# Optimization experiments

Measured on AMD Instinct MI355X. Metric: run time of the kernel, lower is better.

## Reference

```python
"""One inference step of a hybrid decoder trunk (parallel head groups: S5 diagonal SSM + HGRN2 gated linear recurrence, dense SwiGLU FFN).

Inputs:
  x_prompt      (BATCH, SEQ, D_MODEL)       new sequences, positions 0..SEQ-1
  x_sample      (DEC_BATCH, DEC_SEQ, D_MODEL) new tokens of running sequences at positions PAST_LEN..PAST_LEN+DEC_SEQ-1
  state_s5_re   (DEPTH, DEC_BATCH, S5_GROUPS, S5_STATE)  real part of S5 complex state
  state_s5_im   (DEPTH, DEC_BATCH, S5_GROUPS, S5_STATE)  imaginary part of S5 complex state
  state_hgrn    (DEPTH, DEC_BATCH, HG_HEADS, HG_HEAD_DIM, HG_HEAD_DIM)  HGRN2 matrix state
  + weights (leading DEPTH axis where per-layer; lb_param shared across layers)
Output tuple:
  (y_prompt (BATCH, SEQ, D_MODEL), y_sample (DEC_BATCH, DEC_SEQ, D_MODEL),
   s5_re_prompt (DEPTH, BATCH, S5_GROUPS, S5_STATE), s5_im_prompt (same), hgrn_prompt (DEPTH, BATCH, HG_HEADS, HG_HEAD_DIM, HG_HEAD_DIM),
   s5_re_sample (DEPTH, DEC_BATCH, S5_GROUPS, S5_STATE), s5_im_sample (same), hgrn_sample (DEPTH, DEC_BATCH, HG_HEADS, HG_HEAD_DIM, HG_HEAD_DIM))
"""
import math
import jax, jax.numpy as jnp
from jax import lax

D_MODEL = 1024
BATCH = 8
SEQ = 2048
DEPTH = 1
DEC_BATCH = 128
DEC_SEQ = 8

MIX_WIDTH = D_MODEL
S5_WIDTH = MIX_WIDTH // 2
S5_GROUP = 16
S5_GROUPS = S5_WIDTH // S5_GROUP
S5_STATE = 64
HG_WIDTH = MIX_WIDTH - S5_WIDTH
HG_HEAD_DIM = 128
HG_HEADS = HG_WIDTH // HG_HEAD_DIM
HG_CHUNK = 64
IN_COLS = S5_WIDTH + 4 * HG_WIDTH
D_FF = ((-(-8 * D_MODEL // 3) + 255) // 256) * 256
EPS = 1e-6
DT_MIN = 1e-3
DT_MAX = 1e-1


def rmsnorm(x, g):
    xf = x.astype(jnp.float32)
    r = xf * lax.rsqrt(jnp.mean(xf * xf, axis=-1, keepdims=True) + EPS)
    return (r * g.astype(jnp.float32)).astype(x.dtype)


def s5_discretize(a_re, a_im, log_dt, b_re, b_im):
    """Zero-order hold: Abar = exp(A dt), Bbar = (Abar - 1)/A * B (complex, as re/im pairs)."""
    f32 = jnp.float32
    a_re = a_re.astype(f32); a_im = a_im.astype(f32)
    dt = jnp.exp(log_dt.astype(f32))[:, None]
    mag = jnp.exp(a_re * dt)
    ab_re = mag * jnp.cos(a_im * dt)
    ab_im = mag * jnp.sin(a_im * dt)
    den = a_re * a_re + a_im * a_im
    nr = ab_re - 1.0
    ni = ab_im
    f_re = (nr * a_re + ni * a_im) / den
    f_im = (ni * a_re - nr * a_im) / den
    b_re = b_re.astype(f32); b_im = b_im.astype(f32)
    bb_re = f_re[..., None] * b_re - f_im[..., None] * b_im
    bb_im = f_re[..., None] * b_im + f_im[..., None] * b_re
    return ab_re, ab_im, bb_re, bb_im


def s5_combine(e1, e2):
    a1r, a1i, b1r, b1i = e1
    a2r, a2i, b2r, b2i = e2
    return (a2r * a1r - a2i * a1i,
            a2r * a1i + a2i * a1r,
            a2r * b1r - a2i * b1i + b2r,
            a2r * b1i + a2i * b1r + b2i)


def s5_mixer(u, h0_re, h0_im, a_re, a_im, log_dt, b_re, b_im, c_re, c_im, d_skip, w_glu):
    """u: (B, T, S5_WIDTH); h0: (B, G, N). Returns GLU output and final complex state."""
    f32 = jnp.float32
    B_, T, _ = u.shape
    ab_re, ab_im, bb_re, bb_im = s5_discretize(a_re, a_im, log_dt, b_re, b_im)
    uf = u.astype(f32)
    ug = uf.reshape(B_, T, S5_GROUPS, S5_GROUP)
    bu_re = jnp.einsum('btgc,gnc->btgn', ug, bb_re)
    bu_im = jnp.einsum('btgc,gnc->btgn', ug, bb_im)
    h0_re = h0_re.astype(f32); h0_im = h0_im.astype(f32)
    bu_re = bu_re.at[:, 0].add(ab_re * h0_re - ab_im * h0_im)
    bu_im = bu_im.at[:, 0].add(ab_re * h0_im + ab_im * h0_re)
    a_r = jnp.broadcast_to(ab_re, bu_re.shape)
    a_i = jnp.broadcast_to(ab_im, bu_im.shape)
    _, _, h_re, h_im = lax.associative_scan(s5_combine, (a_r, a_i, bu_re, bu_im), axis=1)
    y = (jnp.einsum('btgn,gcn->btgc', h_re, c_re.astype(f32))
         - jnp.einsum('btgn,gcn->btgc', h_im, c_im.astype(f32)))
    y = y.reshape(B_, T, S5_WIDTH) + d_skip.astype(f32) * uf
    g = jax.nn.gelu(y)
    out = g * jax.nn.sigmoid(g @ w_glu.astype(f32))
    return out.astype(u.dtype), h_re[:, -1], h_im[:, -1]


def hgrn2_mixer(q, fz, iv, og, lb, s0, g_norm):
    """q, fz, iv, og: (B, T, HG_WIDTH); lb: (HG_WIDTH,); s0: (B, H, dk, dv).
    f = lb + (1-lb) sigmoid(fz); S_t = diag(f_t) S_{t-1} + (1-f_t) outer i_t; o_t = S_t^T q_t."""
    f32 = jnp.float32
    B_, T, _ = q.shape
    f = lb + (1.0 - lb) * jax.nn.sigmoid(fz.astype(f32))
    log_f = jnp.log(f)
    k = 1.0 - f
    chunk = math.gcd(HG_CHUNK, T)
    n_chunks = T // chunk

    def to_chunks(t):
        t = t.astype(f32).reshape(B_, n_chunks, chunk, HG_HEADS, HG_HEAD_DIM)
        return t.transpose(1, 0, 3, 2, 4)

    qc, kc, vc, lc = (to_chunks(t) for t in (q, k, iv, log_f))
    causal = jnp.tril(jnp.ones((chunk, chunk), dtype=bool))[:, :, None]

    def step(S, xs):
        qb, kb, vb, lfb = xs
        G = jnp.cumsum(lfb, axis=-2)
        diff = G[..., :, None, :] - G[..., None, :, :]
        decay = jnp.where(causal, jnp.exp(jnp.where(causal, diff, 0.0)), 0.0)
        att = jnp.einsum('bhtk,bhsk,bhtsk->bhts', qb, kb, decay)
        o = (jnp.einsum('bhts,bhsv->bhtv', att, vb)
             + jnp.einsum('bhtk,bhkv->bhtv', qb * jnp.exp(G), S))
        g_last = G[..., -1:, :]
        S_new = (jnp.exp(g_last[..., 0, :])[..., None] * S
                 + jnp.einsum('bhsk,bhsv->bhkv', kb * jnp.exp(g_last - G), vb))
        return S_new, o

    S_last, o = lax.scan(step, s0.astype(f32), (qc, kc, vc, lc))
    o = o.transpose(1, 0, 3, 2, 4).reshape(B_, T, HG_HEADS, HG_HEAD_DIM)
    o = o * lax.rsqrt(jnp.mean(o * o, axis=-1, keepdims=True) + EPS) * g_norm.astype(f32)
    gate = jax.nn.silu(og.astype(f32)).reshape(B_, T, HG_HEADS, HG_HEAD_DIM)
    o = (o * gate).reshape(B_, T, HG_WIDTH)
    return o.astype(q.dtype), S_last


def trunk(x, st_re, st_im, st_hg, lb_param, norm_mix, w_in, s5_a_re, s5_a_im, s5_log_dt,
          s5_b_re, s5_b_im, s5_c_re, s5_c_im, s5_d, s5_w_glu, hg_norm, w_out,
          norm_ffn, w_gate, w_up, w_down, norm_final):
    lb_all = jnp.cumsum(jax.nn.softmax(lb_param.astype(jnp.float32), axis=0), axis=0)
    new_re, new_im, new_hg = [], [], []
    for l in range(DEPTH):
        h = rmsnorm(x, norm_mix[l])
        proj = h @ w_in[l]
        u = proj[..., :S5_WIDTH]
        q = proj[..., S5_WIDTH:S5_WIDTH + HG_WIDTH]
        fz = proj[..., S5_WIDTH + HG_WIDTH:S5_WIDTH + 2 * HG_WIDTH]
        iv = proj[..., S5_WIDTH + 2 * HG_WIDTH:S5_WIDTH + 3 * HG_WIDTH]
        og = proj[..., S5_WIDTH + 3 * HG_WIDTH:]
        y5, h_re, h_im = s5_mixer(u, st_re[l], st_im[l], s5_a_re[l], s5_a_im[l], s5_log_dt[l],
                                  s5_b_re[l], s5_b_im[l], s5_c_re[l], s5_c_im[l], s5_d[l], s5_w_glu[l])
        yh, S_hg = hgrn2_mixer(q, fz, iv, og, lb_all[l], st_hg[l], hg_norm[l])
        x = x + jnp.concatenate([y5, yh], axis=-1) @ w_out[l]
        h2 = rmsnorm(x, norm_ffn[l])
        x = x + (jax.nn.silu(h2 @ w_gate[l]) * (h2 @ w_up[l])) @ w_down[l]
        new_re.append(h_re); new_im.append(h_im); new_hg.append(S_hg)
    y = rmsnorm(x, norm_final)
    return y, jnp.stack(new_re), jnp.stack(new_im), jnp.stack(new_hg)


def setup_inputs(seed: int = 0) -> dict:
    key = jax.random.key(seed)
    ks = jax.random.split(key, 32)
    f32 = jnp.float32
    nrm = lambda k, s, sc: jax.random.normal(k, s, f32) * sc
    n_idx = jnp.arange(S5_STATE, dtype=f32)
    a_re = -0.5 * jnp.exp(nrm(ks[5], (DEPTH, S5_GROUPS, S5_STATE), 0.02))
    a_im = jnp.pi * n_idx + nrm(ks[6], (DEPTH, S5_GROUPS, S5_STATE), 0.01)
    log_dt = jax.random.uniform(ks[7], (DEPTH, S5_GROUPS), f32, math.log(DT_MIN), math.log(DT_MAX))
    return {
        "x_prompt": nrm(ks[0], (BATCH, SEQ, D_MODEL), 1.0),
        "x_sample": nrm(ks[1], (DEC_BATCH, DEC_SEQ, D_MODEL), 1.0),
        "state_s5_re": nrm(ks[2], (DEPTH, DEC_BATCH, S5_GROUPS, S5_STATE), 0.5),
        "state_s5_im": nrm(ks[3], (DEPTH, DEC_BATCH, S5_GROUPS, S5_STATE), 0.5),
        "state_hgrn": nrm(ks[4], (DEPTH, DEC_BATCH, HG_HEADS, HG_HEAD_DIM, HG_HEAD_DIM), 0.5),
        "lb_param": nrm(ks[8], (DEPTH + 1, HG_WIDTH), 0.5),
        "norm_mix": 1.0 + nrm(ks[9], (DEPTH, D_MODEL), 0.02),
        "w_in": nrm(ks[10], (DEPTH, D_MODEL, IN_COLS), D_MODEL ** -0.5),
        "s5_a_re": a_re,
        "s5_a_im": a_im,
        "s5_log_dt": log_dt,
        "s5_b_re": nrm(ks[11], (DEPTH, S5_GROUPS, S5_STATE, S5_GROUP), (2 * S5_GROUP) ** -0.5),
        "s5_b_im": nrm(ks[12], (DEPTH, S5_GROUPS, S5_STATE, S5_GROUP), (2 * S5_GROUP) ** -0.5),
        "s5_c_re": nrm(ks[13], (DEPTH, S5_GROUPS, S5_GROUP, S5_STATE), (2 * S5_STATE) ** -0.5),
        "s5_c_im": nrm(ks[14], (DEPTH, S5_GROUPS, S5_GROUP, S5_STATE), (2 * S5_STATE) ** -0.5),
        "s5_d": nrm(ks[15], (DEPTH, S5_WIDTH), 1.0),
        "s5_w_glu": nrm(ks[16], (DEPTH, S5_WIDTH, S5_WIDTH), S5_WIDTH ** -0.5),
        "hg_norm": 1.0 + nrm(ks[17], (DEPTH, HG_HEAD_DIM), 0.02),
        "w_out": nrm(ks[18], (DEPTH, MIX_WIDTH, D_MODEL), MIX_WIDTH ** -0.5),
        "norm_ffn": 1.0 + nrm(ks[19], (DEPTH, D_MODEL), 0.02),
        "w_gate": nrm(ks[20], (DEPTH, D_MODEL, D_FF), D_MODEL ** -0.5),
        "w_up": nrm(ks[21], (DEPTH, D_MODEL, D_FF), D_MODEL ** -0.5),
        "w_down": nrm(ks[22], (DEPTH, D_FF, D_MODEL), D_FF ** -0.5),
        "norm_final": 1.0 + nrm(ks[23], (D_MODEL,), 0.02),
    }


def reference(x_prompt, x_sample, state_s5_re, state_s5_im, state_hgrn, lb_param, norm_mix, w_in,
              s5_a_re, s5_a_im, s5_log_dt, s5_b_re, s5_b_im, s5_c_re, s5_c_im, s5_d, s5_w_glu,
              hg_norm, w_out, norm_ffn, w_gate, w_up, w_down, norm_final):
    f32 = jnp.float32
    bp = x_prompt.shape[0]
    zero_re = jnp.zeros((DEPTH, bp, S5_GROUPS, S5_STATE), f32)
    zero_hg = jnp.zeros((DEPTH, bp, HG_HEADS, HG_HEAD_DIM, HG_HEAD_DIM), f32)
    y_prompt, p_re, p_im, p_hg = trunk(
        x_prompt, zero_re, zero_re, zero_hg, lb_param, norm_mix, w_in, s5_a_re, s5_a_im, s5_log_dt,
        s5_b_re, s5_b_im, s5_c_re, s5_c_im, s5_d, s5_w_glu, hg_norm, w_out,
        norm_ffn, w_gate, w_up, w_down, norm_final)
    y_sample, s_re, s_im, s_hg = trunk(
        x_sample, state_s5_re, state_s5_im, state_hgrn, lb_param, norm_mix, w_in, s5_a_re, s5_a_im,
        s5_log_dt, s5_b_re, s5_b_im, s5_c_re, s5_c_im, s5_d, s5_w_glu, hg_norm, w_out,
        norm_ffn, w_gate, w_up, w_down, norm_final)
    return (y_prompt, y_sample, p_re, p_im, p_hg, s_re, s_im, s_hg)
```

## Files before the change

### kernel.hip

```cpp
#include <hip/hip_runtime.h>
#include <hip/hip_cooperative_groups.h>
#include <cstdio>
#include <cstdint>
namespace cg = cooperative_groups;
#define MK_N_LAUNCHES 1
namespace pg8 {
#define PG8_LAS __attribute__((address_space(3)))
typedef unsigned short bf16_t;
typedef short bf16x8 __attribute__((ext_vector_type(8)));
typedef float f32x4 __attribute__((ext_vector_type(4)));
typedef unsigned u32x4 __attribute__((ext_vector_type(4)));
constexpr int BM = 256, BK = 64, HALF = 128, HTB = HALF * BK * 2  , STAGE_BYTES = 8 * HTB, NXCD = 8, WGM = 8;

__host__ __device__ __forceinline__ int lds_byte(int r, int c) { const int st = (r >> 4) * 2 + (c >> 5), rr = r & 15, cc = c & 31, ob = rr * 64 + cc * 2; return st * 1024 + (ob ^ (((ob >> 9) & 1) << 5)); }
__host__ __device__ __forceinline__ void stage_rc(int b, int& R, int& C) { const int st = b / 1024, sb = b % 1024, swz = sb ^ (((sb >> 9) & 1) << 5); R = (st >> 1) * 16 + swz / 64; C = (st & 1) * 32 + (swz % 64) / 2; }
__host__ __device__ __forceinline__ int perm32(int rho) { const int n = rho >> 4, i = rho & 15; return 8 * (i >> 2) + 4 * n + (i & 3); }

struct Unit { int pm, pn; };
struct Gemm { const bf16_t* A; const bf16_t* Bt; int M, N, K; };

struct StaticOrder {
    int nM, nN, nwg, G, c;
    __host__ __device__ void init(int M, int N, int G_, int c_) { nM = M / BM; nN = N / BM; nwg = nM * nN; G = G_; c = c_; }
    __host__ __device__ bool next(int i, Unit& u) const {
        const long L = (long)i * G + c; if (L >= nwg) return false;
        int wgid = (int)L; { const int q = nwg / NXCD, r = nwg % NXCD, xcd = wgid % NXCD, off = wgid / NXCD; wgid = (xcd < r ? xcd * (q + 1) : r * (q + 1) + (xcd - r) * q) + off; }
        const int nig = WGM * nN, gid = wgid / nig, fm = gid * WGM, gsz = (nM - fm) < WGM ? (nM - fm) : WGM;
        u.pm = fm + ((wgid % nig) % gsz); u.pn = (wgid % nig) / gsz; return true;
    }
    __device__ __forceinline__ void a_ready(const Unit&) const {}
    __device__ __forceinline__ void done(const Unit&) const {}
};

__device__ __forceinline__ unsigned cvt_pk_bf16(float lo, float hi) { unsigned r; asm volatile("v_cvt_pk_bf16_f32 %0, %1, %2" : "=v"(r) : "v"(lo), "v"(hi)); return r; }
template <class Epi, class Sched, bool ALIGN_EPI = false, bool SP2 = false>
__device__ __forceinline__ void gemm_phase(PG8_LAS unsigned char* lds, const Gemm g, const Sched& S, const Epi& E) {
    const int tid = threadIdx.x, wid = __builtin_amdgcn_readfirstlane(tid >> 6), lane = tid & 63, wr = wid >> 2, wc = wid & 3, fr = lane & 15, fq = lane >> 4;
    const int K = g.K, nt = K / BK;
    unsigned voffA[2], voffB[2];
#pragma unroll
    for (int i = 0; i < 2; ++i) { int R, C; stage_rc(tid * 16 + i * 8192, R, C); const int Rb = Epi::PERM ? ((R & ~31) + perm32(R & 31)) : R;
        voffA[i] = (unsigned)(R * K + C) * 2u; voffB[i] = (unsigned)(Rb * K + C) * 2u; }
    const size_t kstep = (size_t)(BK * 2);
    const size_t hstep = (size_t)HALF * K * 2;
    const size_t tstep = 2 * hstep;
    const unsigned ldsw = (unsigned)wid * 1024u;
    const int aoff = lds_byte(wr * 64 + fr, fq * 8), boff = lds_byte(wc * 32 + fr, fq * 8);
#define PG8_SA(b, h) (((b) * 2 + (h)) * HTB)
#define PG8_SB(b, h) ((4 + (b) * 2 + (h)) * HTB)
#define PG8_STAGE(bufoff, gbase, voff) do { _Pragma("unroll") for (int _i = 0; _i < 2; ++_i) \
        __builtin_amdgcn_global_load_lds((const unsigned*)((const char*)(gbase) + (voff)[_i]), (PG8_LAS unsigned*)(lds + (bufoff) + ldsw + _i * 8192), 16, 0, 0); } while (0)
#define PG8_LDA(dst, b, h) do { _Pragma("unroll") for (int m = 0; m < 4; ++m) _Pragma("unroll") for (int k = 0; k < 2; ++k) dst[m][k] = *(const PG8_LAS bf16x8*)(lds + PG8_SA(b, h) + aoff + m * 2048 + k * 1024); } while (0)
#define PG8_LDB(dst, b, h) do { _Pragma("unroll") for (int n = 0; n < 2; ++n) _Pragma("unroll") for (int k = 0; k < 2; ++k) dst[n][k] = *(const PG8_LAS bf16x8*)(lds + PG8_SB(b, h) + boff + n * 2048 + k * 1024); } while (0)
#define PG8_MMA(ai, bj, At, Bt) do { __builtin_amdgcn_s_setprio(1); _Pragma("unroll") for (int m = 0; m < 4; ++m) _Pragma("unroll") for (int n = 0; n < 2; ++n) _Pragma("unroll") for (int k = 0; k < 2; ++k) \
        acc[ai][bj][m][n] = __builtin_amdgcn_mfma_f32_16x16x32_bf16(Bt[n][k], At[m][k], acc[ai][bj][m][n], 0, 0, 0); __builtin_amdgcn_s_setprio(0); } while (0)
#define PG8_WAIT_V(n) asm volatile("s_waitcnt vmcnt(" #n ")" ::: "memory")
#define PG8_WAIT_L(n) asm volatile("s_waitcnt lgkmcnt(" #n ")" ::: "memory")
#define PG8_BAR __builtin_amdgcn_s_barrier()
#define PG8_SCHED __builtin_amdgcn_sched_barrier(0)
    Unit cur, nxt; int ui = 0;
    if (!S.next(0, cur)) return;
    f32x4 acc[2][2][4][2];
#pragma unroll
    for (int a = 0; a < 2; ++a)
#pragma unroll
        for (int b = 0; b < 2; ++b)
#pragma unroll
            for (int m = 0; m < 4; ++m)
#pragma unroll
                for (int n = 0; n < 2; ++n) acc[a][b][m][n] = (f32x4){0.f, 0.f, 0.f, 0.f};
    bf16x8 At[4][2], B0[2][2], B1[2][2];
    const char* cA = (const char*)g.A + (size_t)cur.pm * tstep; const char* cB = (const char*)g.Bt + (size_t)cur.pn * tstep;
    S.a_ready(cur);
    if constexpr (SP2) {
        PG8_STAGE(PG8_SB(0, 0), cB, voffB); PG8_STAGE(PG8_SB(0, 1), cB + hstep, voffB); PG8_STAGE(PG8_SA(0, 0), cA, voffA); PG8_STAGE(PG8_SA(0, 1), cA + hstep, voffA);
        if (wr == 1) PG8_BAR;
        PG8_WAIT_V(2); PG8_BAR;
        PG8_STAGE(PG8_SB(1, 0), cB + kstep, voffB); PG8_STAGE(PG8_SA(1, 0), cA + kstep, voffA); PG8_STAGE(PG8_SB(1, 1), cB + hstep + kstep, voffB);
        PG8_WAIT_V(6); PG8_BAR;
    } else {
        PG8_STAGE(PG8_SB(0, 0), cB, voffB); PG8_STAGE(PG8_SA(0, 0), cA, voffA); PG8_STAGE(PG8_SB(0, 1), cB + hstep, voffB); PG8_STAGE(PG8_SA(0, 1), cA + hstep, voffA);
        if (wr == 1) PG8_BAR;
        PG8_WAIT_V(4); PG8_BAR;
        PG8_STAGE(PG8_SB(1, 0), cB + kstep, voffB); PG8_STAGE(PG8_SA(1, 0), cA + kstep, voffA); PG8_STAGE(PG8_SB(1, 1), cB + hstep + kstep, voffB);
        PG8_WAIT_V(6); PG8_BAR;
    }
    for (;;) {
        const bool has_next = S.next(ui + 1, nxt);
        const char* nA = has_next ? (const char*)g.A + (size_t)nxt.pm * tstep : cA; const char* nB = has_next ? (const char*)g.Bt + (size_t)nxt.pn * tstep : cB;
        for (int t = 0; t < nt; t += 2) {
            const bool last = (t == nt - 2);
            const char* a1 = cA + (size_t)(t + 1) * kstep;
            const char* a2 = last ? nA : cA + (size_t)(t + 2) * kstep; const char* b2 = last ? nB : cB + (size_t)(t + 2) * kstep;
            const char* a3 = a2 + kstep; const char* b3 = b2 + kstep;
            if (last && has_next) S.a_ready(nxt);
            if constexpr (SP2) {
            PG8_LDB(B0, 0, 0); PG8_LDB(B1, 0, 1); PG8_SCHED; PG8_LDA(At, 0, 0); PG8_STAGE(PG8_SA(1, 1), a1 + hstep, voffA);
            PG8_WAIT_V(8); PG8_WAIT_L(0); PG8_BAR; PG8_MMA(0, 0, At, B0); PG8_MMA(0, 1, At, B1); PG8_BAR; PG8_SCHED;
            PG8_LDA(At, 0, 1); PG8_STAGE(PG8_SB(0, 0), b2, voffB); PG8_STAGE(PG8_SB(0, 1), b2 + hstep, voffB); PG8_STAGE(PG8_SA(0, 0), a2, voffA);
            PG8_WAIT_V(8); PG8_WAIT_L(0); PG8_BAR; PG8_MMA(1, 0, At, B0); PG8_MMA(1, 1, At, B1); PG8_BAR; PG8_SCHED;
            PG8_LDB(B0, 1, 0); PG8_LDB(B1, 1, 1); PG8_SCHED; PG8_LDA(At, 1, 0); PG8_STAGE(PG8_SA(0, 1), a2 + hstep, voffA);
            PG8_WAIT_V(8); PG8_WAIT_L(0); PG8_BAR; PG8_MMA(0, 0, At, B0); PG8_MMA(0, 1, At, B1); PG8_BAR; PG8_SCHED;
            PG8_LDA(At, 1, 1); PG8_STAGE(PG8_SB(1, 0), b3, voffB); PG8_STAGE(PG8_SB(1, 1), b3 + hstep, voffB); PG8_STAGE(PG8_SA(1, 0), a3, voffA);
            PG8_WAIT_V(8); PG8_WAIT_L(0); PG8_BAR; PG8_MMA(1, 0, At, B0); PG8_MMA(1, 1, At, B1); PG8_BAR; PG8_SCHED;
            } else {
            PG8_LDB(B0, 0, 0); PG8_SCHED; PG8_LDA(At, 0, 0); PG8_STAGE(PG8_SA(1, 1), a1 + hstep, voffA);
            PG8_WAIT_L(8); PG8_BAR; PG8_WAIT_L(0); PG8_MMA(0, 0, At, B0); PG8_BAR; PG8_SCHED;
            PG8_LDB(B1, 0, 1); PG8_STAGE(PG8_SB(0, 0), b2, voffB);
            PG8_BAR; PG8_WAIT_L(0); PG8_MMA(0, 1, At, B1); PG8_BAR;
            PG8_LDA(At, 0, 1); PG8_STAGE(PG8_SA(0, 0), a2, voffA);
            PG8_BAR; PG8_WAIT_L(0); PG8_MMA(1, 0, At, B0); PG8_BAR; PG8_SCHED;
            PG8_STAGE(PG8_SB(0, 1), b2 + hstep, voffB);
            PG8_WAIT_V(6); PG8_BAR; PG8_MMA(1, 1, At, B1); PG8_BAR;
            PG8_LDB(B0, 1, 0); PG8_SCHED; PG8_LDA(At, 1, 0); PG8_STAGE(PG8_SA(0, 1), a2 + hstep, voffA);
            PG8_WAIT_L(8); PG8_BAR; PG8_WAIT_L(0); PG8_MMA(0, 0, At, B0); PG8_BAR; PG8_SCHED;
            PG8_LDB(B1, 1, 1); PG8_STAGE(PG8_SB(1, 0), b3, voffB);
            PG8_BAR; PG8_WAIT_L(0); PG8_MMA(0, 1, At, B1); PG8_BAR;
            PG8_LDA(At, 1, 1); PG8_STAGE(PG8_SA(1, 0), a3, voffA);
            PG8_BAR; PG8_WAIT_L(0); PG8_MMA(1, 0, At, B0); PG8_BAR; PG8_SCHED;
            PG8_STAGE(PG8_SB(1, 1), b3 + hstep, voffB);
            PG8_WAIT_V(6); PG8_BAR; PG8_MMA(1, 1, At, B1); PG8_BAR;
            }
        }
        if constexpr (ALIGN_EPI) { if (wr == 0) PG8_BAR; }
        if constexpr (!Epi::AFTER_DRAIN) { E(acc, cur, wr, wc, fr, fq); S.done(cur); }
        if (!has_next) break;
#pragma unroll
        for (int a = 0; a < 2; ++a)
#pragma unroll
            for (int b = 0; b < 2; ++b)
#pragma unroll
                for (int m = 0; m < 4; ++m)
#pragma unroll
                    for (int n = 0; n < 2; ++n) acc[a][b][m][n] = (f32x4){0.f, 0.f, 0.f, 0.f};
        cur = nxt; cA = nA; cB = nB; ++ui;
        if constexpr (ALIGN_EPI) { if (wr == 1) PG8_BAR; }
    }
    PG8_WAIT_V(0);
    if constexpr (!ALIGN_EPI) { if (wr == 0) PG8_BAR; }
    PG8_BAR;
    if constexpr (Epi::AFTER_DRAIN) { E.fused(acc, cur, wr, wc, fr, fq, lds, wid, lane); S.done(cur); }
#undef PG8_SA
#undef PG8_SB
#undef PG8_STAGE
#undef PG8_LDA
#undef PG8_LDB
#undef PG8_MMA
#undef PG8_WAIT_V
#undef PG8_WAIT_L
#undef PG8_BAR
#undef PG8_SCHED
}
}

#ifndef S5_SIMPLE
#define S5_SIMPLE 0
#endif
#ifndef HG_SIMPLE
#define HG_SIMPLE 0
#endif
#ifndef REP0
#define REP0 1
#define REP1 1
#define REP2 1
#define REP3 1
#define REP4 1
#define REP6 1
#endif
#ifndef MK_N_LAUNCHES
#define MK_N_LAUNCHES 1
#endif
constexpr int DM = 1024, PB_B = 8, PB_T = 2048, SB_B = 128, SB_T = 8;
constexpr int MP = PB_B * PB_T, MS = SB_B * SB_T, MTOK = MP + MS;
constexpr int S5W = 512, S5G = 32, S5C = 16, S5N = 64;
constexpr int HGW = 512, HD = 128, HH = 4;
constexpr int INC = 2560, DFF = 2816;
constexpr float EPS = 1e-6f;
constexpr int NPH = 10;
constexpr size_t O_Y = 0, O_PRE = (size_t)MTOK * DM, O_PIM = O_PRE + 16384, O_PHG = O_PIM + 16384, O_SRE = O_PHG + 524288, O_SIM = O_SRE + 262144, O_SHG = O_SIM + 262144;
constexpr size_t MiB = 1u << 20;
constexpr size_t WS_CTL = 0, WS_WIN = 2 * MiB, WS_WGLU = 7 * MiB, WS_WOUT = 8 * MiB, WS_WGU = 10 * MiB, WS_WD = 21 * MiB;
constexpr size_t WS_XN = 27 * MiB, WS_PB = 61 * MiB, WS_FZ = 129 * MiB, WS_ACT = 61 * MiB, WS_GY = 163 * MiB, WS_OH = 180 * MiB, WS_MIX = 197 * MiB, WS_END = 231 * MiB;
constexpr int PBW = 2048;
constexpr int LDS_BYTES = 147456;
constexpr int NWAVES = 8;

#define GAS __attribute__((address_space(1)))
#define LAS __attribute__((address_space(3)))
typedef unsigned short bf16;
typedef unsigned v4u __attribute__((ext_vector_type(4)));
typedef unsigned v2u __attribute__((ext_vector_type(2)));
typedef float f32x4 __attribute__((ext_vector_type(4)));
#define LDS_WAIT() asm volatile("s_waitcnt lgkmcnt(0)" ::: "memory")
__device__ __forceinline__ unsigned f2bf(float f) { unsigned u = __builtin_bit_cast(unsigned, f); return (u + 0x7fffu + ((u >> 16) & 1u)) >> 16; }
__device__ __forceinline__ unsigned pk2(float lo, float hi) { return f2bf(lo) | (f2bf(hi) << 16); }
__device__ __forceinline__ float bf2f(unsigned short h) { return __builtin_bit_cast(float, (unsigned)h << 16); }
__device__ __forceinline__ float bflo(unsigned w) { return __builtin_bit_cast(float, w << 16); }
__device__ __forceinline__ float bfhi(unsigned w) { return __builtin_bit_cast(float, w & 0xffff0000u); }
__device__ __forceinline__ float sigmoidf_(float x) { return 1.0f / (1.0f + __expf(-x)); }
__device__ __forceinline__ float siluf_(float x) { return x / (1.0f + __expf(-x)); }
__device__ __forceinline__ float gelu_tanh(float x) { const float z = 1.5957691216057308f * (x + 0.044715f * x * x * x); return x / (1.0f + __expf(-z)); }
__device__ __forceinline__ float wave_sum(float v) {
#pragma unroll
    for (int o = 1; o < 64; o <<= 1) v += __shfl_xor(v, o);
    return v;
}

struct Args { const float* in[24]; float* out; unsigned char* ws; int ph_lo, ph_hi; };

struct Frame {
    LAS unsigned char* lds;
    int tid, lane, wave, G, bid;
    const float* in[24];
    float* out; unsigned char* ws;
};
__device__ __forceinline__ const float* xrow(const Frame& F, int m) { return m < MP ? F.in[0] + (size_t)m * DM : F.in[1] + (size_t)(m - MP) * DM; }

__device__ __forceinline__ void transpose_item(const float* W, int ldw, bf16* WT, int K, int k0, int sn0, int dn0, LAS float* scr, int lane) {
#pragma unroll 8
    for (int i = 0; i < 32; ++i) { const int kk = 2 * i + (lane >> 5); scr[kk * 33 + (lane & 31)] = W[(size_t)(k0 + kk) * ldw + sn0 + (lane & 31)]; }
    LDS_WAIT(); asm volatile("" ::: "memory");
    const int c = lane & 7;
#pragma unroll
    for (int j = 0; j < 4; ++j) { const int n = (lane >> 3) + 8 * j; const LAS float* s = scr + (8 * c) * 33 + n;
        v4u o; o.x = pk2(s[0 * 33], s[1 * 33]); o.y = pk2(s[2 * 33], s[3 * 33]); o.z = pk2(s[4 * 33], s[5 * 33]); o.w = pk2(s[6 * 33], s[7 * 33]);
        *(GAS v4u*)(WT + (size_t)(dn0 + n) * K + k0 + 8 * c) = o; }
    LDS_WAIT(); asm volatile("" ::: "memory");
}
__device__ __forceinline__ void rms_row_bf16(const float* xr_, const float* gain, bf16* orow, int lane) {
    const GAS f32x4* xr = (const GAS f32x4*)xr_ + lane;
    f32x4 v[4]; float s = 0.f;
#pragma unroll
    for (int j = 0; j < 4; ++j) { v[j] = xr[64 * j]; s += (v[j].x * v[j].x + v[j].y * v[j].y) + (v[j].z * v[j].z + v[j].w * v[j].w); }
    const float rstd = 1.0f / sqrtf(wave_sum(s) * (1.0f / DM) + EPS);
    GAS v2u* o8 = (GAS v2u*)orow + lane;
#pragma unroll
    for (int j = 0; j < 4; ++j) { const f32x4 g = ((const GAS f32x4*)gain)[lane + 64 * j]; v2u w; w.x = pk2(v[j].x * rstd * g.x, v[j].y * rstd * g.y); w.y = pk2(v[j].z * rstd * g.z, v[j].w * rstd * g.w); o8[64 * j] = w; }
}

__device__ __forceinline__ void p0_prologue(Frame& F) {
    LAS float* scr = (LAS float*)(F.lds + F.wave * 16384);
    const int gw = F.bid * NWAVES + F.wave, NGW = F.G * NWAVES;
    bf16* WinT = (bf16*)(F.ws + WS_WIN); bf16* WgluT = (bf16*)(F.ws + WS_WGLU); bf16* WoutT = (bf16*)(F.ws + WS_WOUT); bf16* WguT = (bf16*)(F.ws + WS_WGU); bf16* WdT = (bf16*)(F.ws + WS_WD);
    constexpr int I_IN = (DM / 64) * (INC / 32), I_GLU = (S5W / 64) * (S5W / 32), I_OUT = (DM / 64) * (DM / 32), I_G = (DM / 64) * (DFF / 32), I_D = (DFF / 64) * (DM / 32);
    constexpr int NITEMS = I_IN + I_GLU + I_OUT + 2 * I_G + I_D;
    for (int it = gw; it < NITEMS; it += NGW) {
        int r = it;
        if (r < I_IN) { const int nblk = INC / 32, kb = r / nblk, nb = r % nblk, sn0 = nb * 32; const int seg = sn0 / 512, off = sn0 % 512;
            const int dseg = seg == 0 ? 0 : seg == 1 ? 1 : seg == 2 ? 4 : seg == 3 ? 2 : 3;
            transpose_item(F.in[7], INC, WinT, DM, kb * 64, sn0, dseg * 512 + off, scr, F.lane); continue; } r -= I_IN;
        if (r < I_GLU) { const int nblk = S5W / 32, kb = r / nblk, nb = r % nblk; transpose_item(F.in[16], S5W, WgluT, S5W, kb * 64, nb * 32, nb * 32, scr, F.lane); continue; } r -= I_GLU;
        if (r < I_OUT) { const int nblk = DM / 32, kb = r / nblk, nb = r % nblk; transpose_item(F.in[18], DM, WoutT, DM, kb * 64, nb * 32, nb * 32, scr, F.lane); continue; } r -= I_OUT;
        if (r < I_G) { const int nblk = DFF / 32, kb = r / nblk, nb = r % nblk, sn0 = nb * 32; transpose_item(F.in[20], DFF, WguT, DM, kb * 64, sn0, 256 * (sn0 / 128) + (sn0 % 128), scr, F.lane); continue; } r -= I_G;
        if (r < I_G) { const int nblk = DFF / 32, kb = r / nblk, nb = r % nblk, sn0 = nb * 32; transpose_item(F.in[21], DFF, WguT, DM, kb * 64, sn0, 256 * (sn0 / 128) + 128 + (sn0 % 128), scr, F.lane); continue; } r -= I_G;
        { const int nblk = DM / 32, kb = r / nblk, nb = r % nblk; transpose_item(F.in[22], DM, WdT, DFF, kb * 64, nb * 32, nb * 32, scr, F.lane); }
    }
    bf16* XN = (bf16*)(F.ws + WS_XN);
    for (int m = gw; m < MTOK; m += NGW) rms_row_bf16(xrow(F, m), F.in[6], XN + (size_t)m * DM, F.lane);
}

using pg8::Unit; using pg8::u32x4; using pg8::cvt_pk_bf16; using pg8::BM; using pg8::HALF;
struct EpiIn {
    static constexpr bool PERM = true, AFTER_DRAIN = false;
    bf16* PB; float* FZ;
    __device__ __forceinline__ void operator()(const pg8::f32x4 (&acc)[2][2][4][2], const Unit& u, int wr, int wc, int fr, int fq) const {
        const int row0 = u.pm * BM + wr * 64 + fr;
        if (u.pn < 8) { const int col0 = u.pn * BM + wc * 32 + 8 * fq;
#pragma unroll
            for (int ai = 0; ai < 2; ++ai)
#pragma unroll
                for (int m = 0; m < 4; ++m) { bf16* rowp = PB + (size_t)(row0 + ai * HALF + m * 16) * PBW + col0;
#pragma unroll
                    for (int bj = 0; bj < 2; ++bj) { const pg8::f32x4 v0 = acc[ai][bj][m][0], v1 = acc[ai][bj][m][1]; u32x4 w; w.x = cvt_pk_bf16(v0[0], v0[1]); w.y = cvt_pk_bf16(v0[2], v0[3]); w.z = cvt_pk_bf16(v1[0], v1[1]); w.w = cvt_pk_bf16(v1[2], v1[3]);
                        *(u32x4*)(rowp + bj * HALF) = w; } }
        } else { const int col0 = (u.pn - 8) * BM + wc * 32 + 8 * fq;
#pragma unroll
            for (int ai = 0; ai < 2; ++ai)
#pragma unroll
                for (int m = 0; m < 4; ++m) { float* rowp = FZ + (size_t)(row0 + ai * HALF + m * 16) * 512 + col0;
#pragma unroll
                    for (int bj = 0; bj < 2; ++bj)
#pragma unroll
                        for (int n = 0; n < 2; ++n) *(pg8::f32x4*)(rowp + bj * HALF + 4 * n) = acc[ai][bj][m][n]; }
        }
    }
};
struct EpiGlu {
    static constexpr bool PERM = true, AFTER_DRAIN = false;
    const bf16* GY; bf16* MIX;
    __device__ __forceinline__ void operator()(const pg8::f32x4 (&acc)[2][2][4][2], const Unit& u, int wr, int wc, int fr, int fq) const {
        const int row0 = u.pm * BM + wr * 64 + fr, col0 = u.pn * BM + wc * 32 + 8 * fq;
#pragma unroll
        for (int ai = 0; ai < 2; ++ai)
#pragma unroll
            for (int m = 0; m < 4; ++m) { const size_t r = (size_t)(row0 + ai * HALF + m * 16);
#pragma unroll
                for (int bj = 0; bj < 2; ++bj) { const u32x4 g = *(const u32x4*)(GY + r * 512 + col0 + bj * HALF); const pg8::f32x4 v0 = acc[ai][bj][m][0], v1 = acc[ai][bj][m][1];
                    u32x4 w; w.x = cvt_pk_bf16(bflo(g.x) * sigmoidf_(v0[0]), bfhi(g.x) * sigmoidf_(v0[1])); w.y = cvt_pk_bf16(bflo(g.y) * sigmoidf_(v0[2]), bfhi(g.y) * sigmoidf_(v0[3]));
                    w.z = cvt_pk_bf16(bflo(g.z) * sigmoidf_(v1[0]), bfhi(g.z) * sigmoidf_(v1[1])); w.w = cvt_pk_bf16(bflo(g.w) * sigmoidf_(v1[2]), bfhi(g.w) * sigmoidf_(v1[3]));
                    *(u32x4*)(MIX + r * DM + col0 + bj * HALF) = w; } }
    }
};
struct EpiOut {
    static constexpr bool PERM = false, AFTER_DRAIN = false;
    const float* xp; const float* xs; float* Y;
    __device__ __forceinline__ void operator()(const pg8::f32x4 (&acc)[2][2][4][2], const Unit& u, int wr, int wc, int fr, int fq) const {
        const int row0 = u.pm * BM + wr * 64 + fr, col0 = u.pn * BM + wc * 32 + 4 * fq;
        const float* xb = (u.pm < MP / BM) ? xp : xs - (size_t)MP * DM;
#pragma unroll
        for (int ai = 0; ai < 2; ++ai)
#pragma unroll
            for (int m = 0; m < 4; ++m) { const size_t off = (size_t)(row0 + ai * HALF + m * 16) * DM + col0;
#pragma unroll
                for (int bj = 0; bj < 2; ++bj)
#pragma unroll
                    for (int n = 0; n < 2; ++n) { const pg8::f32x4 xv = *(const pg8::f32x4*)(xb + off + bj * HALF + n * 16); *(pg8::f32x4*)(Y + off + bj * HALF + n * 16) = xv + acc[ai][bj][m][n]; } }
    }
};
struct EpiAct {
    static constexpr bool PERM = true, AFTER_DRAIN = false;
    bf16* ACT;
    __device__ __forceinline__ void operator()(const pg8::f32x4 (&acc)[2][2][4][2], const Unit& u, int wr, int wc, int fr, int fq) const {
        const int row0 = u.pm * BM + wr * 64 + fr, col0 = u.pn * HALF + wc * 32 + 8 * fq;
#pragma unroll
        for (int ai = 0; ai < 2; ++ai)
#pragma unroll
            for (int m = 0; m < 4; ++m) { const pg8::f32x4 g0 = acc[ai][0][m][0], g1 = acc[ai][0][m][1], u0 = acc[ai][1][m][0], u1 = acc[ai][1][m][1];
                u32x4 w; w.x = cvt_pk_bf16(siluf_(g0[0]) * u0[0], siluf_(g0[1]) * u0[1]); w.y = cvt_pk_bf16(siluf_(g0[2]) * u0[2], siluf_(g0[3]) * u0[3]);
                w.z = cvt_pk_bf16(siluf_(g1[0]) * u1[0], siluf_(g1[1]) * u1[1]); w.w = cvt_pk_bf16(siluf_(g1[2]) * u1[2], siluf_(g1[3]) * u1[3]);
                *(u32x4*)(ACT + (size_t)(row0 + ai * HALF + m * 16) * DFF + col0) = w; }
    }
};
struct EpiDown {
    static constexpr bool PERM = false, AFTER_DRAIN = false;
    float* Y;
    __device__ __forceinline__ void operator()(const pg8::f32x4 (&acc)[2][2][4][2], const Unit& u, int wr, int wc, int fr, int fq) const {
        const int row0 = u.pm * BM + wr * 64 + fr, col0 = u.pn * BM + wc * 32 + 4 * fq;
#pragma unroll
        for (int ai = 0; ai < 2; ++ai)
#pragma unroll
            for (int m = 0; m < 4; ++m) { const size_t off = (size_t)(row0 + ai * HALF + m * 16) * DM + col0;
#pragma unroll
                for (int bj = 0; bj < 2; ++bj)
#pragma unroll
                    for (int n = 0; n < 2; ++n) { float* p = Y + off + bj * HALF + n * 16; const pg8::f32x4 xv = *(const pg8::f32x4*)p; *(pg8::f32x4*)p = xv + acc[ai][bj][m][n]; } }
    }
};

typedef float f32x16 __attribute__((ext_vector_type(16)));
typedef short s16x8 __attribute__((ext_vector_type(8)));
constexpr int S5_LD = 136;
constexpr int L5_WG = 0, L5_VG = 34816, L5_KC = 69632, L5_U = 74240, L5_HS = 91648, L5_HL = 109056, L5_PW = 141824;
template <int MODE> __device__ __forceinline__ void s5_fast_item(Frame& F, int item) {
    const int tid = F.tid, lane = F.lane, wave = F.wave;
    const int g = item & 31, b8 = item >> 5;
    LAS bf16* WgT = (LAS bf16*)(F.lds + L5_WG); LAS bf16* VgT = (LAS bf16*)(F.lds + L5_VG); LAS bf16* Kc = (LAS bf16*)(F.lds + L5_KC);
    LAS bf16* Us = (LAS bf16*)(F.lds + L5_U); LAS bf16* HS = (LAS bf16*)(F.lds + L5_HS); LAS float* HL = (LAS float*)(F.lds + L5_HL);
    LAS float* Pre = (LAS float*)(F.lds + L5_PW); LAS float* Pim = Pre + 9 * 64;
    LAS float* Cre = HL, * Cim = HL + 1024, * Bre = HL + 2048, * Bim = HL + 3072; LAS float* Ff = HL + 4096;
    if (tid < 64) { const int n = tid;
        const float a_re = F.in[8][g * S5N + n], a_im = F.in[9][g * S5N + n], dt = expf(F.in[10][g]);
        const float mag = expf(a_re * dt), ab_re = mag * cosf(a_im * dt), ab_im = mag * sinf(a_im * dt);
        const float den = a_re * a_re + a_im * a_im, nr = ab_re - 1.0f, ni = ab_im;
        Ff[n] = (nr * a_re + ni * a_im) / den; Ff[64 + n] = (ni * a_re - nr * a_im) / den;
        float pr = 1.f, pi = 0.f;
#pragma unroll
        for (int j = 0; j < 9; ++j) { Pre[j * 64 + n] = pr; Pim[j * 64 + n] = pi; const float t = pr * ab_re - pi * ab_im; pi = pr * ab_im + pi * ab_re; pr = t; }
    }
    __syncthreads();
#pragma unroll
    for (int i = 0; i < 2; ++i) { const int idx = tid + 512 * i;
        { const int c = idx >> 6, n = idx & 63; Cre[c * 64 + n] = F.in[13][(size_t)(g * 16 + c) * S5N + n]; Cim[c * 64 + n] = F.in[14][(size_t)(g * 16 + c) * S5N + n]; }
        { const int n = idx >> 4, c = idx & 15; const float br = F.in[11][(size_t)(g * S5N + n) * 16 + c], bi = F.in[12][(size_t)(g * S5N + n) * 16 + c], fr = Ff[n], fi = Ff[64 + n];
          Bre[n * 16 + c] = fr * br - fi * bi; Bim[n * 16 + c] = fr * bi + fi * br; } }
    __syncthreads();
#pragma unroll 1
    for (int i = 0; i < 4; ++i) { const int idx = tid + 512 * i, j = idx >> 8, c = (idx >> 4) & 15, cp = idx & 15; float acc = 0.f;
        for (int n = 0; n < 64; ++n) { const float cr = Cre[c * 64 + n], ci = Cim[c * 64 + n], pr = Pre[j * 64 + n], pi = Pim[j * 64 + n];
            const float xr = cr * pr - ci * pi, xi = cr * pi + ci * pr; acc += xr * Bre[n * 16 + cp] - xi * Bim[n * 16 + cp]; }
        Kc[idx] = (bf16)f2bf(acc); }
    if (tid < 256) Kc[2048 + tid] = 0;
#pragma unroll 4
    for (int i = 0; i < 32; ++i) { const int idx = tid + 512 * i, np = idx >> 7, k = idx & 127, s = k >> 4, cp = k & 15, n = np & 63;
        const float pr = Pre[(7 - s) * 64 + n], pi = Pim[(7 - s) * 64 + n], br = Bre[n * 16 + cp], bi = Bim[n * 16 + cp];
        WgT[np * S5_LD + k] = (bf16)f2bf(np < 64 ? pr * br - pi * bi : pr * bi + pi * br); }
#pragma unroll 4
    for (int i = 0; i < 32; ++i) { const int idx = tid + 512 * i, col = idx >> 7, np = idx & 127, t = col >> 4, c = col & 15, n = np & 63;
        const float pr = Pre[(t + 1) * 64 + n], pi = Pim[(t + 1) * 64 + n], cr = Cre[c * 64 + n], ci = Cim[c * 64 + n];
        VgT[col * S5_LD + np] = (bf16)f2bf(np < 64 ? cr * pr - ci * pi : -(cr * pi + ci * pr)); }
    __syncthreads();
    if (MODE == 1) return;
    const bf16* PB = (const bf16*)(F.ws + WS_PB); bf16* GY = (bf16*)(F.ws + WS_GY);
    const int rb = wave >> 2, cb = wave & 3, r32 = lane & 31, hh = lane >> 5;
    float h_re = 0.f, h_im = 0.f;
    const float p8r = Pre[8 * 64 + lane], p8i = Pim[8 * 64 + lane];
    const float dl = F.in[15][g * 16 + (lane & 15)];
    for (int seg = 0; seg < 5; ++seg) {
        const bool samp = (seg == 4);
        const int tok0 = samp ? MP + 128 * b8 : b8 * PB_T + seg * 512;
        const int ntok = samp ? 128 : 512;
        if (tid < ntok) { const v4u* src = (const v4u*)(PB + (size_t)(tok0 + tid) * PBW + g * 16); const v4u a = src[0], b = src[1];
            LAS v4u* dst = (LAS v4u*)(Us + (tid >> 3) * S5_LD + (tid & 7) * 16); dst[0] = a; dst[1] = b; }
        __syncthreads();
        { f32x16 acc = {};
#pragma unroll
          for (int s = 0; s < 8; ++s) { const s16x8 a = *(const LAS s16x8*)(Us + (32 * rb + r32) * S5_LD + s * 16 + 8 * hh); const s16x8 b = *(const LAS s16x8*)(WgT + (32 * cb + r32) * S5_LD + s * 16 + 8 * hh);
              acc = __builtin_amdgcn_mfma_f32_32x32x16_bf16(a, b, acc, 0, 0, 0); }
#pragma unroll
          for (int r = 0; r < 16; ++r) HL[(32 * rb + (r & 3) + 8 * (r >> 2) + 4 * hh) * 128 + 32 * cb + r32] = acc[r]; }
        __syncthreads();
        if (wave == 0) {
            if (!samp) {
#pragma unroll 8
                for (int c = 0; c < 64; ++c) { const float xr = HL[c * 128 + lane], xi = HL[c * 128 + 64 + lane];
                    HS[c * S5_LD + lane] = (bf16)f2bf(h_re); HS[c * S5_LD + 64 + lane] = (bf16)f2bf(h_im);
                    const float nr = p8r * h_re - p8i * h_im + xr, ni = p8r * h_im + p8i * h_re + xi; h_re = nr; h_im = ni; }
                if (seg == 3) { F.out[O_PRE + (size_t)(b8 * S5G + g) * S5N + lane] = h_re; F.out[O_PIM + (size_t)(b8 * S5G + g) * S5N + lane] = h_im; }
            } else {
#pragma unroll 4
                for (int r = 0; r < 16; ++r) { const size_t idx = (size_t)((16 * b8 + r) * S5G + g) * S5N + lane; const float sr = F.in[2][idx], si = F.in[3][idx];
                    HS[r * S5_LD + lane] = (bf16)f2bf(sr); HS[r * S5_LD + 64 + lane] = (bf16)f2bf(si);
                    F.out[O_SRE + idx] = p8r * sr - p8i * si + HL[r * 128 + lane]; F.out[O_SIM + idx] = p8r * si + p8i * sr + HL[r * 128 + 64 + lane]; }
            }
        }
        __syncthreads();
        if (MODE != 2 && !(samp && rb == 1)) { f32x16 acc = {};
            const int tl = 2 * cb + ((lane >> 4) & 1), c = lane & 15;
#pragma unroll
            for (int s = 0; s < 8; ++s) if (s <= 2 * cb + 1) { const int j = tl - s, jj = j < 0 ? 8 : j;
                const s16x8 a = *(const LAS s16x8*)(Us + (32 * rb + r32) * S5_LD + s * 16 + 8 * hh); const s16x8 b = *(const LAS s16x8*)(Kc + (jj * 16 + c) * 16 + 8 * hh);
                acc = __builtin_amdgcn_mfma_f32_32x32x16_bf16(a, b, acc, 0, 0, 0); }
#pragma unroll
            for (int kb = 0; kb < 8; ++kb) { const s16x8 a = *(const LAS s16x8*)(HS + (32 * rb + r32) * S5_LD + kb * 16 + 8 * hh); const s16x8 b = *(const LAS s16x8*)(VgT + (32 * cb + r32) * S5_LD + kb * 16 + 8 * hh);
                acc = __builtin_amdgcn_mfma_f32_32x32x16_bf16(a, b, acc, 0, 0, 0); }
#pragma unroll
            for (int r = 0; r < 16; ++r) { const int row = 32 * rb + (r & 3) + 8 * (r >> 2) + 4 * hh;
                if (!samp || row < 16) { const float u = bf2f(Us[row * S5_LD + tl * 16 + c]); const float y = acc[r] + dl * u;
                    GY[(size_t)(tok0 + row * 8 + tl) * S5W + g * 16 + c] = (bf16)f2bf(gelu_tanh(y)); } }
        }
        __syncthreads();
    }
}
typedef float f32x4v __attribute__((ext_vector_type(4)));
constexpr int HG_LDQ = 136, HG_LDT = 72;
constexpr size_t WS_DSC = WS_XN;
constexpr size_t WS_DEC = WS_CTL + 1 * MiB;
#define HG_GATES(NEEDQ) \
    float gl[16], kk[16], qq[16]; float run = 0.f; \
    _Pragma("unroll") for (int i = 0; i < 16; ++i) { const size_t tok = (size_t)(tok0 + 16 * tq + i); const float fz = FZ[tok * 512 + col]; if (NEEDQ) qq[i] = bf2f(PB[tok * PBW + 512 + col]); \
        const float sg = 1.0f / (1.0f + __expf(-fz)), f = lb + (1.0f - lb) * sg; kk[i] = 1.0f - f; run += __log2f(f); gl[i] = run; } \
    TOT[tq * 128 + ch] = run;
#define HG_VT_LOAD() \
    _Pragma("unroll") for (int i = 0; i < 2; ++i) { const int p = tid + 512 * i, vg = p >> 6, tk = p & 63; const v4u w = *(const v4u*)(PB + (size_t)(tok0 + tk) * PBW + 1024 + h * HD + vg * 8); \
        LAS bf16* d = Vt + (vg * 8) * HG_LDT + tk; d[0] = (bf16)(w.x & 0xffffu); d[HG_LDT] = (bf16)(w.x >> 16); d[2 * HG_LDT] = (bf16)(w.y & 0xffffu); d[3 * HG_LDT] = (bf16)(w.y >> 16); \
        d[4 * HG_LDT] = (bf16)(w.z & 0xffffu); d[5 * HG_LDT] = (bf16)(w.z >> 16); d[6 * HG_LDT] = (bf16)(w.w & 0xffffu); d[7 * HG_LDT] = (bf16)(w.w >> 16); }

constexpr int LA_KT = 0, LA_VT = 18432, LA_TOT = 36864;
__device__ __forceinline__ void hgA_item(Frame& F, int item) {
    const int tid = F.tid, lane = F.lane, wave = F.wave;
    const int bh = item >> 5, chunk = item & 31, b = bh >> 2, h = bh & 3, tok0 = b * PB_T + chunk * 64;
    LAS bf16* Kt = (LAS bf16*)(F.lds + LA_KT); LAS bf16* Vt = (LAS bf16*)(F.lds + LA_VT); LAS float* TOT = (LAS float*)(F.lds + LA_TOT);
    const bf16* PB = (const bf16*)(F.ws + WS_PB); const float* FZ = (const float*)(F.ws + WS_FZ);
    bf16* DSC = (bf16*)(F.ws + WS_DSC) + (size_t)item * HD * HD; float* DEC = (float*)(F.ws + WS_DEC) + (size_t)item * HD;
    const int ch = tid & 127, tq = tid >> 7, col = h * HD + ch;
    const float lb = 1.0f / (1.0f + expf(F.in[5][512 + col] - F.in[5][col]));
    HG_GATES(false)
    HG_VT_LOAD()
    __syncthreads();
    { const float t0 = TOT[ch], t1 = TOT[128 + ch], t2 = TOT[256 + ch], t3 = TOT[384 + ch];
      const float glast = (t0 + t1) + (t2 + t3), off = (tq == 0 ? 0.f : tq == 1 ? t0 : tq == 2 ? t0 + t1 : t0 + t1 + t2);
      unsigned kp[8];
#pragma unroll
      for (int i = 0; i < 16; ++i) { const unsigned kb = f2bf(kk[i] * __builtin_amdgcn_exp2f(glast - (off + gl[i]))); if (i & 1) kp[i >> 1] |= kb << 16; else kp[i >> 1] = kb; }
      LAS v4u* kd = (LAS v4u*)(Kt + ch * HG_LDT + 16 * tq); v4u a, c2; a.x = kp[0]; a.y = kp[1]; a.z = kp[2]; a.w = kp[3]; c2.x = kp[4]; c2.y = kp[5]; c2.z = kp[6]; c2.w = kp[7]; kd[0] = a; kd[1] = c2;
      if (tq == 0) DEC[ch] = __builtin_amdgcn_exp2f(glast); }
    __syncthreads();
    { const int r32 = lane & 31, hh = lane >> 5, kb = wave >> 1;
#pragma unroll
      for (int vbi = 0; vbi < 2; ++vbi) { const int vb = 2 * (wave & 1) + vbi; f32x16 acc = {};
#pragma unroll
          for (int ks = 0; ks < 4; ++ks) { const s16x8 a = *(const LAS s16x8*)(Kt + (32 * kb + r32) * HG_LDT + 16 * ks + 8 * hh); const s16x8 bb = *(const LAS s16x8*)(Vt + (32 * vb + r32) * HG_LDT + 16 * ks + 8 * hh);
              acc = __builtin_amdgcn_mfma_f32_32x32x16_bf16(a, bb, acc, 0, 0, 0); }
          bf16* dst = DSC + (size_t)(32 * vb + r32) * HD + 32 * kb + 4 * hh;
#pragma unroll
          for (int q = 0; q < 4; ++q) { v2u w; w.x = pk2(acc[4 * q], acc[4 * q + 1]); w.y = pk2(acc[4 * q + 2], acc[4 * q + 3]); *(v2u*)(dst + 8 * q) = w; } } }
    __syncthreads();
}
__device__ __forceinline__ void hg_scan(Frame& F) {
    bf16* DSC = (bf16*)(F.ws + WS_DSC); const float* DEC = (const float*)(F.ws + WS_DEC);
    for (int T = F.bid * 512 + F.tid; T < 32 * 4096; T += F.G * 512) {
        const int bh = T >> 12, e = T & 4095, v = e >> 5, k4 = (e & 31) * 4;
        f32x4 S = {0.f, 0.f, 0.f, 0.f};
#pragma unroll 1
        for (int c0 = 0; c0 < 32; c0 += 8) {
            v2u x[8]; f32x4 d[8];
#pragma unroll
            for (int c = 0; c < 8; ++c) { const size_t it = (size_t)(bh * 32 + c0 + c); x[c] = *(const v2u*)(DSC + (it * HD + v) * HD + k4); d[c] = *(const f32x4*)(DEC + it * HD + k4); }
#pragma unroll
            for (int c = 0; c < 8; ++c) { const size_t it = (size_t)(bh * 32 + c0 + c); v2u o; o.x = pk2(S.x, S.y); o.y = pk2(S.z, S.w); *(v2u*)(DSC + (it * HD + v) * HD + k4) = o;
                S.x = d[c].x * S.x + bflo(x[c].x); S.y = d[c].y * S.y + bfhi(x[c].x); S.z = d[c].z * S.z + bflo(x[c].y); S.w = d[c].w * S.w + bfhi(x[c].y); }
        }
        float* o = F.out + O_PHG + (size_t)bh * HD * HD + (size_t)k4 * HD + v;
        o[0] = S.x; o[HD] = S.y; o[2 * HD] = S.z; o[3 * HD] = S.w;
    }
}
constexpr int LC_QS = 0, LC_QH = 17408, LC_KS = 34816, LC_VT = 52224, LC_AT = 70656, LC_SC = 79872, LC_TOT = 114688, LC_SS = 116736;
__device__ __forceinline__ void hgC_item(Frame& F, int item) {
    const int tid = F.tid, lane = F.lane, wave = F.wave;
    const int bh = item >> 5, chunk = item & 31, b = bh >> 2, h = bh & 3, tok0 = b * PB_T + chunk * 64;
    LAS bf16* Qs = (LAS bf16*)(F.lds + LC_QS); LAS bf16* Qh = (LAS bf16*)(F.lds + LC_QH); LAS bf16* Ks = (LAS bf16*)(F.lds + LC_KS); LAS bf16* Vt = (LAS bf16*)(F.lds + LC_VT);
    LAS bf16* At = (LAS bf16*)(F.lds + LC_AT); LAS bf16* SC = (LAS bf16*)(F.lds + LC_SC); LAS float* TOT = (LAS float*)(F.lds + LC_TOT); LAS float* SS = (LAS float*)(F.lds + LC_SS);
    const bf16* PB = (const bf16*)(F.ws + WS_PB); const float* FZ = (const float*)(F.ws + WS_FZ); bf16* MIX = (bf16*)(F.ws + WS_MIX);
    const bf16* DSC = (const bf16*)(F.ws + WS_DSC) + (size_t)item * HD * HD;
    const int ch = tid & 127, tq = tid >> 7, col = h * HD + ch;
    const float lb = 1.0f / (1.0f + expf(F.in[5][512 + col] - F.in[5][col]));
#pragma unroll
    for (int i = 0; i < 4; ++i) { const int p = tid + 512 * i, v = p >> 4, kg = (p & 15) * 8; *(LAS v4u*)(SC + v * HG_LDQ + kg) = *(const v4u*)(DSC + (size_t)v * HD + kg); }
    HG_GATES(true)
    HG_VT_LOAD()
    __syncthreads();
    { const float t0 = TOT[ch], t1 = TOT[128 + ch], t2 = TOT[256 + ch];
      const float gref = t0 + t1, off = (tq == 0 ? 0.f : tq == 1 ? t0 : tq == 2 ? gref : gref + t2);
#pragma unroll
      for (int i = 0; i < 16; ++i) { const float G = off + gl[i], e1 = __builtin_amdgcn_exp2f(G - gref), e2 = __builtin_amdgcn_rcpf(e1), e3 = __builtin_amdgcn_exp2f(G);
          Qs[(16 * tq + i) * HG_LDQ + ch] = (bf16)f2bf(qq[i] * e1); Ks[(16 * tq + i) * HG_LDQ + ch] = (bf16)f2bf(kk[i] * e2); Qh[(16 * tq + i) * HG_LDQ + ch] = (bf16)f2bf(qq[i] * e3); } }
    __syncthreads();
    const int r32 = lane & 31, hh = lane >> 5;
    if (wave < 4) { const int tb = wave >> 1, sb = wave & 1; f32x16 acc = {};
        if (sb <= tb) {
#pragma unroll
            for (int ks = 0; ks < 8; ++ks) { const s16x8 a = *(const LAS s16x8*)(Qs + (32 * tb + r32) * HG_LDQ + 16 * ks + 8 * hh); const s16x8 bb = *(const LAS s16x8*)(Ks + (32 * sb + r32) * HG_LDQ + 16 * ks + 8 * hh);
                acc = __builtin_amdgcn_mfma_f32_32x32x16_bf16(a, bb, acc, 0, 0, 0); } }
        const int s = 32 * sb + r32;
#pragma unroll
        for (int r = 0; r < 16; ++r) { const int t = 32 * tb + (r & 3) + 8 * (r >> 2) + 4 * hh; At[t * HG_LDT + s] = (s <= t) ? (bf16)f2bf(acc[r]) : (bf16)0; } }
    __syncthreads();
    const int tb = wave >> 2, vb = wave & 3, t = 32 * tb + r32;
    v2u og[4];
#pragma unroll
    for (int q = 0; q < 4; ++q) og[q] = *(const v2u*)(PB + (size_t)(tok0 + t) * PBW + 1536 + h * HD + 32 * vb + 8 * q + 4 * hh);
    f32x16 acc = {};
#pragma unroll
    for (int ks = 0; ks < 4; ++ks) if (ks < 2 * tb + 2) { const s16x8 a = *(const LAS s16x8*)(Vt + (32 * vb + r32) * HG_LDT + 16 * ks + 8 * hh); const s16x8 bb = *(const LAS s16x8*)(At + t * HG_LDT + 16 * ks + 8 * hh);
        acc = __builtin_amdgcn_mfma_f32_32x32x16_bf16(a, bb, acc, 0, 0, 0); }
#pragma unroll
    for (int ks = 0; ks < 8; ++ks) { const s16x8 a = *(const LAS s16x8*)(SC + (32 * vb + r32) * HG_LDQ + 16 * ks + 8 * hh); const s16x8 bb = *(const LAS s16x8*)(Qh + t * HG_LDQ + 16 * ks + 8 * hh);
        acc = __builtin_amdgcn_mfma_f32_32x32x16_bf16(a, bb, acc, 0, 0, 0); }
    { float ss = 0.f;
#pragma unroll
      for (int r = 0; r < 16; ++r) ss += acc[r] * acc[r];
      ss += __shfl_xor(ss, 32);
      if (hh == 0) SS[t * 4 + vb] = ss; }
    __syncthreads();
    { const f32x4 s4 = *(const LAS f32x4*)(SS + t * 4); const float rstd = 1.0f / sqrtf(((s4.x + s4.y) + (s4.z + s4.w)) * (1.0f / HD) + EPS);
#pragma unroll
      for (int q = 0; q < 4; ++q) { const int v0 = 32 * vb + 8 * q + 4 * hh; const f32x4 gn = *(const GAS f32x4*)(F.in[17] + v0);
          v2u w; w.x = pk2(acc[4 * q] * rstd * gn.x * siluf_(bflo(og[q].x)), acc[4 * q + 1] * rstd * gn.y * siluf_(bfhi(og[q].x)));
          w.y = pk2(acc[4 * q + 2] * rstd * gn.z * siluf_(bflo(og[q].y)), acc[4 * q + 3] * rstd * gn.w * siluf_(bfhi(og[q].y)));
          *(v2u*)(MIX + (size_t)(tok0 + t) * DM + 512 + h * HD + v0) = w; } }
    __syncthreads();
}
constexpr int LX_Q = 0, LX_K2 = 4096, LX_K3 = 8192, LX_V = 12288, LX_DEC = 16384, LX_ATT = 16896, LX_OP = 17152, LX_OT = 33536;
__device__ __forceinline__ void hgrn_sample_item(Frame& F, int idx) {
    const int tid = F.tid, b = idx >> 2, h = idx & 3;
    LAS float* Qs = (LAS float*)(F.lds + LX_Q); LAS float* K2 = (LAS float*)(F.lds + LX_K2); LAS float* K3 = (LAS float*)(F.lds + LX_K3); LAS float* Vs = (LAS float*)(F.lds + LX_V);
    LAS float* DEC = (LAS float*)(F.lds + LX_DEC); LAS float* ATT = (LAS float*)(F.lds + LX_ATT); LAS float* OP = (LAS float*)(F.lds + LX_OP); LAS float* OT = (LAS float*)(F.lds + LX_OT);
    const bf16* PB = (const bf16*)(F.ws + WS_PB); const float* FZ = (const float*)(F.ws + WS_FZ); bf16* MIX = (bf16*)(F.ws + WS_MIX);
    const float* S0 = F.in[4] + (size_t)idx * HD * HD; float* Sout = F.out + O_SHG + (size_t)idx * HD * HD;
    const int tok0 = MP + b * SB_T;
    const int v = tid & 127, kq = tid >> 7;
    float s0[32];
#pragma unroll
    for (int j = 0; j < 32; ++j) s0[j] = S0[(size_t)(32 * kq + j) * HD + v];
    if (tid < 128) { const int col = h * HD + tid; const float lb = 1.0f / (1.0f + expf(F.in[5][512 + col] - F.in[5][col]));
        float gl[8], kk[8], qq[8]; float run = 0.f;
#pragma unroll
        for (int t = 0; t < 8; ++t) { const size_t tok = (size_t)(tok0 + t); const float fz = FZ[tok * 512 + col]; qq[t] = bf2f(PB[tok * PBW + 512 + col]);
            const float sg = 1.0f / (1.0f + __expf(-fz)), f = lb + (1.0f - lb) * sg; kk[t] = 1.0f - f; run += __log2f(f); gl[t] = run; }
#pragma unroll
        for (int t = 0; t < 8; ++t) { Qs[t * 128 + tid] = qq[t] * __builtin_amdgcn_exp2f(gl[t]); K2[t * 128 + tid] = kk[t] * __builtin_amdgcn_exp2f(-gl[t]); K3[t * 128 + tid] = kk[t] * __builtin_amdgcn_exp2f(run - gl[t]); }
        DEC[tid] = __builtin_amdgcn_exp2f(run);
    } else if (tid < 256) { const int vv = tid - 128;
#pragma unroll
        for (int t = 0; t < 8; ++t) Vs[t * 128 + vv] = bf2f(PB[(size_t)(tok0 + t) * PBW + 1024 + h * HD + vv]);
    }
    __syncthreads();
    { const int p = tid >> 3, part = tid & 7, t = p >> 3, s = p & 7; float a = 0.f;
#pragma unroll
      for (int j = 0; j < 16; ++j) a += Qs[t * 128 + part + 8 * j] * K2[s * 128 + part + 8 * j];
      a += __shfl_xor(a, 1); a += __shfl_xor(a, 2); a += __shfl_xor(a, 4);
      if (part == 0) ATT[p] = (s <= t) ? a : 0.f; }
    float vr[8], o[8];
#pragma unroll
    for (int t = 0; t < 8; ++t) { vr[t] = Vs[t * 128 + v]; o[t] = 0.f; }
#pragma unroll
    for (int j = 0; j < 32; ++j) { const int k = 32 * kq + j; const float sv = s0[j]; float sn = DEC[k] * sv;
#pragma unroll
        for (int t = 0; t < 8; ++t) { o[t] += Qs[t * 128 + k] * sv; sn += K3[t * 128 + k] * vr[t]; }
        Sout[(size_t)k * HD + v] = sn; }
#pragma unroll
    for (int t = 0; t < 8; ++t) OP[(kq * 8 + t) * 128 + v] = o[t];
    __syncthreads();
#pragma unroll
    for (int r = 0; r < 2; ++r) { const int e = tid + 512 * r, t = e >> 7, vv = e & 127;
        float acc = (OP[(0 * 8 + t) * 128 + vv] + OP[(1 * 8 + t) * 128 + vv]) + (OP[(2 * 8 + t) * 128 + vv] + OP[(3 * 8 + t) * 128 + vv]);
#pragma unroll
        for (int s = 0; s < 8; ++s) acc += ATT[t * 8 + s] * Vs[s * 128 + vv];
        OT[t * 128 + vv] = acc; }
    __syncthreads();
    { const int t = F.wave, lane = F.lane; const float o0 = OT[t * 128 + 2 * lane], o1 = OT[t * 128 + 2 * lane + 1];
      const float rstd = 1.0f / sqrtf(wave_sum(o0 * o0 + o1 * o1) * (1.0f / HD) + EPS);
      const unsigned gw2 = *(const unsigned*)(PB + (size_t)(tok0 + t) * PBW + 1536 + h * HD + 2 * lane);
      const float g0 = F.in[17][2 * lane], g1 = F.in[17][2 * lane + 1];
      *(unsigned*)(MIX + (size_t)(tok0 + t) * DM + 512 + h * HD + 2 * lane) = pk2(o0 * rstd * g0 * siluf_(bflo(gw2)), o1 * rstd * g1 * siluf_(bfhi(gw2))); }
    __syncthreads();
}
__device__ __forceinline__ void final_norm_row(Frame& F, int m) {
    GAS f32x4* xr = (GAS f32x4*)(F.out + O_Y + (size_t)m * DM) + F.lane;
    f32x4 v[4]; float s = 0.f;
#pragma unroll
    for (int j = 0; j < 4; ++j) { v[j] = xr[64 * j]; s += (v[j].x * v[j].x + v[j].y * v[j].y) + (v[j].z * v[j].z + v[j].w * v[j].w); }
    const float rstd = 1.0f / sqrtf(wave_sum(s) * (1.0f / DM) + EPS);
#pragma unroll
    for (int j = 0; j < 4; ++j) { const f32x4 g = ((const GAS f32x4*)F.in[23])[F.lane + 64 * j]; f32x4 o; o.x = v[j].x * rstd * g.x; o.y = v[j].y * rstd * g.y; o.z = v[j].z * rstd * g.z; o.w = v[j].w * rstd * g.w; xr[64 * j] = o; }
}

typedef GAS unsigned gu32;
#define RLX_AGENT __ATOMIC_RELAXED, __HIP_MEMORY_SCOPE_AGENT
constexpr int MISC_OFF = LDS_BYTES - 512;
constexpr int CW_QUEUE = 8192;
constexpr int CW_BAR = 4096;
constexpr size_t CTL_ZERO_BYTES = 65536;
#define XB_TMO      128
#define XB_XCNT(j)  (256  + 64 * (j))
#define XB_XSUB(j)  (1280 + 64 * (j))
#define XB_XGEN(j)  (2304 + 64 * (j))
#define XB_TOP      3328
#define XB_TOPGEN   3392
#define XCD_BAR_WORDS 3456
#define XB_SPIN_CAP (1u << 18)

__device__ __forceinline__ unsigned xb_ld(unsigned* p)              { return __hip_atomic_load(p, __ATOMIC_RELAXED, __HIP_MEMORY_SCOPE_AGENT); }
__device__ __forceinline__ unsigned xb_add(unsigned* p, unsigned v) { return __hip_atomic_fetch_add(p, v, __ATOMIC_RELAXED, __HIP_MEMORY_SCOPE_AGENT); }
__device__ __forceinline__ unsigned xb_xcc_id() { return (unsigned)__builtin_amdgcn_s_getreg((3 << 11) | 20) & 0xFu; }
#define XB_SPIN(cond, bar) do { unsigned _sp = 0; while (cond) { __builtin_amdgcn_s_sleep(1); \
    if ((++_sp & 255u) == 0u) { if (xb_ld(&(bar)[XB_TMO])) break; if (_sp > XB_SPIN_CAP) { atomicAdd(&(bar)[XB_TMO], 1u); break; } } } } while (0)

struct XcdBarrier {
    unsigned* bar; unsigned x;
    volatile LAS unsigned* st;
};

__device__ __forceinline__ XcdBarrier xcd_barrier_post(unsigned* bar, volatile LAS unsigned* st) {
    XcdBarrier b; b.bar = bar; b.x = xb_xcc_id(); b.st = st;
    if (threadIdx.x == 0) (void)xb_add(&bar[XB_XCNT(b.x)], 1u);
    return b;
}
__device__ __forceinline__ void xcd_barrier_complete(unsigned* bar, unsigned x, unsigned& nloc, unsigned& nx) {
    const unsigned G = gridDim.x * gridDim.y * gridDim.z;
    unsigned sum, cnt, mine, sp = 0u;
    for (;;) {
        sum = 0u; cnt = 0u; mine = 0u;
#pragma unroll
        for (unsigned j = 0; j < 16; ++j) { const unsigned c = xb_ld(&bar[XB_XCNT(j)]); sum += c; cnt += (c > 0u) ? 1u : 0u; mine = (j == x) ? c : mine; }
        if (sum == G) break;
        __builtin_amdgcn_s_sleep(1);
        if ((++sp & 255u) == 0u) { if (xb_ld(&bar[XB_TMO])) break; if (sp > XB_SPIN_CAP) { atomicAdd(&bar[XB_TMO], 1u); break; } }
    }
    nloc = mine > 0u ? mine : 1u; nx = cnt > 0u ? cnt : 1u;
}

__device__ __forceinline__ void xcd_barrier(const XcdBarrier& b) {
    asm volatile("s_waitcnt vmcnt(0)" ::: "memory");
    __syncthreads();
    if (threadIdx.x == 0) {
        unsigned* bar = b.bar;
        __builtin_amdgcn_s_waitcnt(0);
        unsigned nloc = b.st[0], nx = b.st[1];
        if (nloc == 0u) { xcd_barrier_complete(bar, b.x, nloc, nx); b.st[0] = nloc; b.st[1] = nx; }
        const unsigned old = xb_add(&bar[XB_XSUB(b.x)], 1u);
        const unsigned gen = old / nloc;
        if (old + 1u == (gen + 1u) * nloc) {
            __builtin_amdgcn_fence(__ATOMIC_RELEASE, "agent");
            asm volatile("s_waitcnt vmcnt(0)" ::: "memory");
            const unsigned og = xb_add(&bar[XB_TOP], 1u);
            const unsigned tg = og / nx;
            if (og + 1u == (tg + 1u) * nx) xb_add(&bar[XB_TOPGEN], 1u);
            else XB_SPIN(xb_ld(&bar[XB_TOPGEN]) == tg, bar);
            __builtin_amdgcn_fence(__ATOMIC_ACQUIRE, "agent");
            xb_add(&bar[XB_XGEN(b.x)], 1u);
            asm volatile("s_waitcnt vmcnt(0)" ::: "memory");
        } else {
            XB_SPIN(xb_ld(&bar[XB_XGEN(b.x)]) == gen, bar);
            __builtin_amdgcn_fence(__ATOMIC_ACQUIRE, "agent");
            asm volatile("s_waitcnt vmcnt(0)" ::: "memory");
        }
    }
    __syncthreads();
}

__global__ void __launch_bounds__(NWAVES * 64, 2) mk_fwd(Args args) {
    extern __shared__ __attribute__((aligned(16))) unsigned char lds[];
    Frame F;
    F.lds = (LAS unsigned char*)lds;
    F.tid = threadIdx.x; F.lane = F.tid & 63; F.wave = __builtin_amdgcn_readfirstlane(F.tid >> 6);
    F.G = gridDim.x; F.bid = blockIdx.x;
#pragma unroll
    for (int i = 0; i < 24; ++i) F.in[i] = args.in[i];
    F.out = args.out; F.ws = args.ws;
    const int lo = args.ph_lo, hi = args.ph_hi;
#define IN(k) (lo <= (k) && (k) < hi)
#if MK_N_LAUNCHES == 1
    volatile LAS unsigned* MISC = (volatile LAS unsigned*)(F.lds + MISC_OFF);
    if (F.tid < 32) MISC[F.tid] = 0u;
    __syncthreads();
    XcdBarrier bar = xcd_barrier_post((unsigned*)(F.ws + WS_CTL) + CW_BAR, MISC + 8);
#define SEAM(k) do { if (IN(k) && IN((k) + 1)) xcd_barrier(bar); } while (0)
#else
#define SEAM(k) do { } while (0)
#endif
    const int gw = F.bid * NWAVES + F.wave, NGW = F.G * NWAVES;
    bf16* XN = (bf16*)(F.ws + WS_XN); bf16* PB = (bf16*)(F.ws + WS_PB); float* FZ = (float*)(F.ws + WS_FZ); bf16* GY = (bf16*)(F.ws + WS_GY);
    bf16* MIX = (bf16*)(F.ws + WS_MIX); bf16* ACT = (bf16*)(F.ws + WS_ACT);

    if (IN(0)) { p0_prologue(F); } SEAM(0);
    if (IN(1)) {
        pg8::Gemm g{XN, (const bf16*)(F.ws + WS_WIN), MTOK, INC, DM}; pg8::StaticOrder S; S.init(MTOK, INC, F.G, F.bid);
        EpiIn E{PB, FZ};
        pg8::gemm_phase<EpiIn, pg8::StaticOrder, true, true>(F.lds, g, S, E);
    } SEAM(1);
    if (IN(2)) {
        for (int it = F.bid; it < 256; it += F.G) { s5_fast_item<0>(F, it); __syncthreads(); }
        for (int it = F.bid; it < 1024; it += F.G) hgA_item(F, it);
        for (int it = F.bid; it < SB_B * HH; it += F.G) hgrn_sample_item(F, it);
    } SEAM(2);
    if (IN(3)) { hg_scan(F); } SEAM(3);
    if (IN(4)) {
        pg8::Gemm g{GY, (const bf16*)(F.ws + WS_WGLU), MTOK, S5W, S5W}; pg8::StaticOrder S; S.init(MTOK, S5W, F.G, F.bid);
        EpiGlu E{GY, MIX};
        pg8::gemm_phase<EpiGlu, pg8::StaticOrder, true, true>(F.lds, g, S, E);
        __syncthreads();
        gu32* ctr = (gu32*)(F.ws + WS_CTL) + CW_QUEUE; volatile LAS int* slot = (volatile LAS int*)(F.lds + MISC_OFF + 64);
        for (;;) { if (F.tid == 0) *slot = (int)__hip_atomic_fetch_add(ctr, 1u, RLX_AGENT); __syncthreads(); const int it = *slot; if (it >= 1024) break; hgC_item(F, it); }
    } SEAM(4);
    if (IN(5)) {
        pg8::Gemm g{MIX, (const bf16*)(F.ws + WS_WOUT), MTOK, DM, DM}; pg8::StaticOrder S; S.init(MTOK, DM, F.G, F.bid);
        EpiOut E{F.in[0], F.in[1], F.out + O_Y};
        pg8::gemm_phase<EpiOut, pg8::StaticOrder, true, true>(F.lds, g, S, E);
    } SEAM(5);
    if (IN(6)) {
        for (int m = gw; m < MTOK; m += NGW) rms_row_bf16(F.out + O_Y + (size_t)m * DM, F.in[19], XN + (size_t)m * DM, F.lane);
    } SEAM(6);
    if (IN(7)) {
        pg8::Gemm g{XN, (const bf16*)(F.ws + WS_WGU), MTOK, 2 * DFF, DM}; pg8::StaticOrder S; S.init(MTOK, 2 * DFF, F.G, F.bid);
        EpiAct E{ACT};
        pg8::gemm_phase<EpiAct, pg8::StaticOrder, true, true>(F.lds, g, S, E);
    } SEAM(7);
    if (IN(8)) {
        pg8::Gemm g{ACT, (const bf16*)(F.ws + WS_WD), MTOK, DM, DFF}; pg8::StaticOrder S; S.init(MTOK, DM, F.G, F.bid);
        EpiDown E{F.out + O_Y};
        pg8::gemm_phase<EpiDown, pg8::StaticOrder, true, true>(F.lds, g, S, E);
    } SEAM(8);
    if (IN(9)) {
        for (int m = gw; m < MTOK; m += NGW) final_norm_row(F, m);
    }
#undef IN
#undef SEAM
}

extern "C" void kernel_launch(void* const* d_in, const int* in_sizes, int n_in, void* d_out, int out_size, void* d_ws, size_t ws_size, hipStream_t stream) {
    static int grid = 0;
    if (grid == 0) {
        if (n_in != 24 || ws_size < WS_END) { fprintf(stderr, "kernel_launch: unexpected n_in %d / ws %zu\n", n_in, ws_size); grid = -1; return; }
        int dev = 0, cus = 0, per_cu = 0;
        if (hipGetDevice(&dev) != hipSuccess || hipDeviceGetAttribute(&cus, hipDeviceAttributeMultiprocessorCount, dev) != hipSuccess) { grid = -1; return; }
        if (hipFuncSetAttribute((const void*)mk_fwd, hipFuncAttributeMaxDynamicSharedMemorySize, LDS_BYTES) != hipSuccess) { fprintf(stderr, "kernel_launch: hipFuncSetAttribute failed\n"); grid = -1; return; }
        if (hipOccupancyMaxActiveBlocksPerMultiprocessor(&per_cu, (const void*)mk_fwd, NWAVES * 64, LDS_BYTES) != hipSuccess || per_cu < 1) { fprintf(stderr, "kernel_launch: occupancy query says %d\n", per_cu); per_cu = 1; }
        (void)hipGetLastError();
        grid = cus;
    }
    if (grid < 0) return;
    if (hipMemsetAsync((char*)d_ws + WS_CTL, 0, CTL_ZERO_BYTES, stream) != hipSuccess) { fprintf(stderr, "kernel_launch: memset failed\n"); return; }
    Args a{};
    for (int i = 0; i < 24; ++i) a.in[i] = (const float*)d_in[i];
    a.out = (float*)d_out; a.ws = (unsigned char*)d_ws;
#if MK_N_LAUNCHES == 1
    a.ph_lo = 0; a.ph_hi = NPH;
    void* kargs[] = {&a};
    hipError_t e = hipLaunchCooperativeKernel((const void*)mk_fwd, dim3(grid), dim3(NWAVES * 64), kargs, LDS_BYTES, stream);
    if (e != hipSuccess) fprintf(stderr, "kernel_launch: cooperative launch failed: %s (grid %d)\n", hipGetErrorString(e), grid);
#else
    for (int p = 0; p < NPH; ++p) { a.ph_lo = p; a.ph_hi = p + 1; hipLaunchKernelGGL(mk_fwd, dim3(grid), dim3(NWAVES * 64), LDS_BYTES, stream, a); }
#endif
}
```

Measured before the change: 797.3 us.

## Precompute S5 tables in prologue, group-major U5/GY layout, parallel chunked S5 scan

```diff
diff --git a/kernel.hip b/kernel.hip
--- a/kernel.hip
+++ b/kernel.hip
@@ -33,17 +33,18 @@
 };
 
 __device__ __forceinline__ unsigned cvt_pk_bf16(float lo, float hi) { unsigned r; asm volatile("v_cvt_pk_bf16_f32 %0, %1, %2" : "=v"(r) : "v"(lo), "v"(hi)); return r; }
-template <class Epi, class Sched, bool ALIGN_EPI = false, bool SP2 = false>
+template <class Epi, class Sched, bool ALIGN_EPI = false, bool SP2 = false, bool AGM = false  >
 __device__ __forceinline__ void gemm_phase(PG8_LAS unsigned char* lds, const Gemm g, const Sched& S, const Epi& E) {
     const int tid = threadIdx.x, wid = __builtin_amdgcn_readfirstlane(tid >> 6), lane = tid & 63, wr = wid >> 2, wc = wid & 3, fr = lane & 15, fq = lane >> 4;
     const int K = g.K, nt = K / BK;
     unsigned voffA[2], voffB[2];
 #pragma unroll
     for (int i = 0; i < 2; ++i) { int R, C; stage_rc(tid * 16 + i * 8192, R, C); const int Rb = Epi::PERM ? ((R & ~31) + perm32(R & 31)) : R;
-        voffA[i] = (unsigned)(R * K + C) * 2u; voffB[i] = (unsigned)(Rb * K + C) * 2u; }
+        voffA[i] = AGM ? (unsigned)((((C >> 4) * g.M + R) * 16 + (C & 15)) * 2) : (unsigned)(R * K + C) * 2u; voffB[i] = (unsigned)(Rb * K + C) * 2u; }
     const size_t kstep = (size_t)(BK * 2);
     const size_t hstep = (size_t)HALF * K * 2;
     const size_t tstep = 2 * hstep;
+    const size_t kstepA = AGM ? (size_t)4 * g.M * 32 : kstep, hstepA = AGM ? (size_t)HALF * 32 : hstep, tstepA = 2 * hstepA;
     const unsigned ldsw = (unsigned)wid * 1024u;
     const int aoff = lds_byte(wr * 64 + fr, fq * 8), boff = lds_byte(wc * 32 + fr, fq * 8);
 #define PG8_SA(b, h) (((b) * 2 + (h)) * HTB)
@@ -70,41 +71,41 @@
 #pragma unroll
                 for (int n = 0; n < 2; ++n) acc[a][b][m][n] = (f32x4){0.f, 0.f, 0.f, 0.f};
     bf16x8 At[4][2], B0[2][2], B1[2][2];
-    const char* cA = (const char*)g.A + (size_t)cur.pm * tstep; const char* cB = (const char*)g.Bt + (size_t)cur.pn * tstep;
+    const char* cA = (const char*)g.A + (size_t)cur.pm * tstepA; const char* cB = (const char*)g.Bt + (size_t)cur.pn * tstep;
     S.a_ready(cur);
     if constexpr (SP2) {
-        PG8_STAGE(PG8_SB(0, 0), cB, voffB); PG8_STAGE(PG8_SB(0, 1), cB + hstep, voffB); PG8_STAGE(PG8_SA(0, 0), cA, voffA); PG8_STAGE(PG8_SA(0, 1), cA + hstep, voffA);
+        PG8_STAGE(PG8_SB(0, 0), cB, voffB); PG8_STAGE(PG8_SB(0, 1), cB + hstep, voffB); PG8_STAGE(PG8_SA(0, 0), cA, voffA); PG8_STAGE(PG8_SA(0, 1), cA + hstepA, voffA);
         if (wr == 1) PG8_BAR;
         PG8_WAIT_V(2); PG8_BAR;
-        PG8_STAGE(PG8_SB(1, 0), cB + kstep, voffB); PG8_STAGE(PG8_SA(1, 0), cA + kstep, voffA); PG8_STAGE(PG8_SB(1, 1), cB + hstep + kstep, voffB);
+        PG8_STAGE(PG8_SB(1, 0), cB + kstep, voffB); PG8_STAGE(PG8_SA(1, 0), cA + kstepA, voffA); PG8_STAGE(PG8_SB(1, 1), cB + hstep + kstep, voffB);
         PG8_WAIT_V(6); PG8_BAR;
     } else {
-        PG8_STAGE(PG8_SB(0, 0), cB, voffB); PG8_STAGE(PG8_SA(0, 0), cA, voffA); PG8_STAGE(PG8_SB(0, 1), cB + hstep, voffB); PG8_STAGE(PG8_SA(0, 1), cA + hstep, voffA);
+        PG8_STAGE(PG8_SB(0, 0), cB, voffB); PG8_STAGE(PG8_SA(0, 0), cA, voffA); PG8_STAGE(PG8_SB(0, 1), cB + hstep, voffB); PG8_STAGE(PG8_SA(0, 1), cA + hstepA, voffA);
         if (wr == 1) PG8_BAR;
         PG8_WAIT_V(4); PG8_BAR;
-        PG8_STAGE(PG8_SB(1, 0), cB + kstep, voffB); PG8_STAGE(PG8_SA(1, 0), cA + kstep, voffA); PG8_STAGE(PG8_SB(1, 1), cB + hstep + kstep, voffB);
+        PG8_STAGE(PG8_SB(1, 0), cB + kstep, voffB); PG8_STAGE(PG8_SA(1, 0), cA + kstepA, voffA); PG8_STAGE(PG8_SB(1, 1), cB + hstep + kstep, voffB);
         PG8_WAIT_V(6); PG8_BAR;
     }
     for (;;) {
         const bool has_next = S.next(ui + 1, nxt);
-        const char* nA = has_next ? (const char*)g.A + (size_t)nxt.pm * tstep : cA; const char* nB = has_next ? (const char*)g.Bt + (size_t)nxt.pn * tstep : cB;
+        const char* nA = has_next ? (const char*)g.A + (size_t)nxt.pm * tstepA : cA; const char* nB = has_next ? (const char*)g.Bt + (size_t)nxt.pn * tstep : cB;
         for (int t = 0; t < nt; t += 2) {
             const bool last = (t == nt - 2);
-            const char* a1 = cA + (size_t)(t + 1) * kstep;
-            const char* a2 = last ? nA : cA + (size_t)(t + 2) * kstep; const char* b2 = last ? nB : cB + (size_t)(t + 2) * kstep;
-            const char* a3 = a2 + kstep; const char* b3 = b2 + kstep;
+            const char* a1 = cA + (size_t)(t + 1) * kstepA;
+            const char* a2 = last ? nA : cA + (size_t)(t + 2) * kstepA; const char* b2 = last ? nB : cB + (size_t)(t + 2) * kstep;
+            const char* a3 = a2 + kstepA; const char* b3 = b2 + kstep;
             if (last && has_next) S.a_ready(nxt);
             if constexpr (SP2) {
-            PG8_LDB(B0, 0, 0); PG8_LDB(B1, 0, 1); PG8_SCHED; PG8_LDA(At, 0, 0); PG8_STAGE(PG8_SA(1, 1), a1 + hstep, voffA);
+            PG8_LDB(B0, 0, 0); PG8_LDB(B1, 0, 1); PG8_SCHED; PG8_LDA(At, 0, 0); PG8_STAGE(PG8_SA(1, 1), a1 + hstepA, voffA);
             PG8_WAIT_V(8); PG8_WAIT_L(0); PG8_BAR; PG8_MMA(0, 0, At, B0); PG8_MMA(0, 1, At, B1); PG8_BAR; PG8_SCHED;
             PG8_LDA(At, 0, 1); PG8_STAGE(PG8_SB(0, 0), b2, voffB); PG8_STAGE(PG8_SB(0, 1), b2 + hstep, voffB); PG8_STAGE(PG8_SA(0, 0), a2, voffA);
             PG8_WAIT_V(8); PG8_WAIT_L(0); PG8_BAR; PG8_MMA(1, 0, At, B0); PG8_MMA(1, 1, At, B1); PG8_BAR; PG8_SCHED;
-            PG8_LDB(B0, 1, 0); PG8_LDB(B1, 1, 1); PG8_SCHED; PG8_LDA(At, 1, 0); PG8_STAGE(PG8_SA(0, 1), a2 + hstep, voffA);
+            PG8_LDB(B0, 1, 0); PG8_LDB(B1, 1, 1); PG8_SCHED; PG8_LDA(At, 1, 0); PG8_STAGE(PG8_SA(0, 1), a2 + hstepA, voffA);
             PG8_WAIT_V(8); PG8_WAIT_L(0); PG8_BAR; PG8_MMA(0, 0, At, B0); PG8_MMA(0, 1, At, B1); PG8_BAR; PG8_SCHED;
             PG8_LDA(At, 1, 1); PG8_STAGE(PG8_SB(1, 0), b3, voffB); PG8_STAGE(PG8_SB(1, 1), b3 + hstep, voffB); PG8_STAGE(PG8_SA(1, 0), a3, voffA);
             PG8_WAIT_V(8); PG8_WAIT_L(0); PG8_BAR; PG8_MMA(1, 0, At, B0); PG8_MMA(1, 1, At, B1); PG8_BAR; PG8_SCHED;
             } else {
-            PG8_LDB(B0, 0, 0); PG8_SCHED; PG8_LDA(At, 0, 0); PG8_STAGE(PG8_SA(1, 1), a1 + hstep, voffA);
+            PG8_LDB(B0, 0, 0); PG8_SCHED; PG8_LDA(At, 0, 0); PG8_STAGE(PG8_SA(1, 1), a1 + hstepA, voffA);
             PG8_WAIT_L(8); PG8_BAR; PG8_WAIT_L(0); PG8_MMA(0, 0, At, B0); PG8_BAR; PG8_SCHED;
             PG8_LDB(B1, 0, 1); PG8_STAGE(PG8_SB(0, 0), b2, voffB);
             PG8_BAR; PG8_WAIT_L(0); PG8_MMA(0, 1, At, B1); PG8_BAR;
@@ -112,7 +113,7 @@
             PG8_BAR; PG8_WAIT_L(0); PG8_MMA(1, 0, At, B0); PG8_BAR; PG8_SCHED;
             PG8_STAGE(PG8_SB(0, 1), b2 + hstep, voffB);
             PG8_WAIT_V(6); PG8_BAR; PG8_MMA(1, 1, At, B1); PG8_BAR;
-            PG8_LDB(B0, 1, 0); PG8_SCHED; PG8_LDA(At, 1, 0); PG8_STAGE(PG8_SA(0, 1), a2 + hstep, voffA);
+            PG8_LDB(B0, 1, 0); PG8_SCHED; PG8_LDA(At, 1, 0); PG8_STAGE(PG8_SA(0, 1), a2 + hstepA, voffA);
             PG8_WAIT_L(8); PG8_BAR; PG8_WAIT_L(0); PG8_MMA(0, 0, At, B0); PG8_BAR; PG8_SCHED;
             PG8_LDB(B1, 1, 1); PG8_STAGE(PG8_SB(1, 0), b3, voffB);
             PG8_BAR; PG8_WAIT_L(0); PG8_MMA(0, 1, At, B1); PG8_BAR;
@@ -180,7 +181,7 @@
 constexpr size_t O_Y = 0, O_PRE = (size_t)MTOK * DM, O_PIM = O_PRE + 16384, O_PHG = O_PIM + 16384, O_SRE = O_PHG + 524288, O_SIM = O_SRE + 262144, O_SHG = O_SIM + 262144;
 constexpr size_t MiB = 1u << 20;
 constexpr size_t WS_CTL = 0, WS_WIN = 2 * MiB, WS_WGLU = 7 * MiB, WS_WOUT = 8 * MiB, WS_WGU = 10 * MiB, WS_WD = 21 * MiB;
-constexpr size_t WS_XN = 27 * MiB, WS_PB = 61 * MiB, WS_FZ = 129 * MiB, WS_ACT = 61 * MiB, WS_GY = 163 * MiB, WS_OH = 180 * MiB, WS_MIX = 197 * MiB, WS_END = 231 * MiB;
+constexpr size_t WS_XN = 27 * MiB, WS_PB = 61 * MiB, WS_FZ = 129 * MiB, WS_ACT = 61 * MiB, WS_GY = 163 * MiB, WS_OH = 180 * MiB, WS_MIX = 197 * MiB, WS_END = 234 * MiB;
 constexpr int PBW = 2048;
 constexpr int LDS_BYTES = 147456;
 constexpr int NWAVES = 8;
@@ -238,7 +239,9 @@
     for (int j = 0; j < 4; ++j) { const f32x4 g = ((const GAS f32x4*)gain)[lane + 64 * j]; v2u w; w.x = pk2(v[j].x * rstd * g.x, v[j].y * rstd * g.y); w.y = pk2(v[j].z * rstd * g.z, v[j].w * rstd * g.w); o8[64 * j] = w; }
 }
 
+__device__ __forceinline__ void s5_tables_item(Frame& F, int item);
 __device__ __forceinline__ void p0_prologue(Frame& F) {
+    for (int it = F.bid; it < 256; it += F.G) s5_tables_item(F, it);
     LAS float* scr = (LAS float*)(F.lds + F.wave * 16384);
     const int gw = F.bid * NWAVES + F.wave, NGW = F.G * NWAVES;
     bf16* WinT = (bf16*)(F.ws + WS_WIN); bf16* WgluT = (bf16*)(F.ws + WS_WGLU); bf16* WoutT = (bf16*)(F.ws + WS_WOUT); bf16* WguT = (bf16*)(F.ws + WS_WGU); bf16* WdT = (bf16*)(F.ws + WS_WD);
@@ -262,10 +265,18 @@
 using pg8::Unit; using pg8::u32x4; using pg8::cvt_pk_bf16; using pg8::BM; using pg8::HALF;
 struct EpiIn {
     static constexpr bool PERM = true, AFTER_DRAIN = false;
-    bf16* PB; float* FZ;
+    bf16* PB; float* FZ; bf16* U5;
     __device__ __forceinline__ void operator()(const pg8::f32x4 (&acc)[2][2][4][2], const Unit& u, int wr, int wc, int fr, int fq) const {
         const int row0 = u.pm * BM + wr * 64 + fr;
-        if (u.pn < 8) { const int col0 = u.pn * BM + wc * 32 + 8 * fq;
+        if (u.pn < 2) { const int col0 = u.pn * BM + wc * 32 + 8 * fq;
+#pragma unroll
+            for (int ai = 0; ai < 2; ++ai)
+#pragma unroll
+                for (int m = 0; m < 4; ++m) { const size_t r = (size_t)(row0 + ai * HALF + m * 16);
+#pragma unroll
+                    for (int bj = 0; bj < 2; ++bj) { const int col = col0 + bj * HALF; const pg8::f32x4 v0 = acc[ai][bj][m][0], v1 = acc[ai][bj][m][1]; u32x4 w; w.x = cvt_pk_bf16(v0[0], v0[1]); w.y = cvt_pk_bf16(v0[2], v0[3]); w.z = cvt_pk_bf16(v1[0], v1[1]); w.w = cvt_pk_bf16(v1[2], v1[3]);
+                        *(u32x4*)(U5 + ((size_t)(col >> 4) * MTOK + r) * 16 + (col & 15)) = w; } }
+        } else if (u.pn < 8) { const int col0 = u.pn * BM + wc * 32 + 8 * fq;
 #pragma unroll
             for (int ai = 0; ai < 2; ++ai)
 #pragma unroll
@@ -295,7 +306,7 @@
 #pragma unroll
             for (int m = 0; m < 4; ++m) { const size_t r = (size_t)(row0 + ai * HALF + m * 16);
 #pragma unroll
-                for (int bj = 0; bj < 2; ++bj) { const u32x4 g = *(const u32x4*)(GY + r * 512 + col0 + bj * HALF); const pg8::f32x4 v0 = acc[ai][bj][m][0], v1 = acc[ai][bj][m][1];
+                for (int bj = 0; bj < 2; ++bj) { const int col = col0 + bj * HALF; const u32x4 g = *(const u32x4*)(GY + ((size_t)(col >> 4) * MTOK + r) * 16 + (col & 15)); const pg8::f32x4 v0 = acc[ai][bj][m][0], v1 = acc[ai][bj][m][1];
                     u32x4 w; w.x = cvt_pk_bf16(bflo(g.x) * sigmoidf_(v0[0]), bfhi(g.x) * sigmoidf_(v0[1])); w.y = cvt_pk_bf16(bflo(g.y) * sigmoidf_(v0[2]), bfhi(g.y) * sigmoidf_(v0[3]));
                     w.z = cvt_pk_bf16(bflo(g.z) * sigmoidf_(v1[0]), bfhi(g.z) * sigmoidf_(v1[1])); w.w = cvt_pk_bf16(bflo(g.w) * sigmoidf_(v1[2]), bfhi(g.w) * sigmoidf_(v1[3]));
                     *(u32x4*)(MIX + r * DM + col0 + bj * HALF) = w; } }
@@ -349,15 +360,13 @@
 
 typedef float f32x16 __attribute__((ext_vector_type(16)));
 typedef short s16x8 __attribute__((ext_vector_type(8)));
+constexpr size_t WS_U5 = WS_OH, WS_T5 = 231 * MiB;
+constexpr size_t T5_STRIDE = 73728, T5_VG = 32768, T5_KC = 65536;
 constexpr int S5_LD = 136;
-constexpr int L5_WG = 0, L5_VG = 34816, L5_KC = 69632, L5_U = 74240, L5_HS = 91648, L5_HL = 109056, L5_PW = 141824;
-template <int MODE> __device__ __forceinline__ void s5_fast_item(Frame& F, int item) {
-    const int tid = F.tid, lane = F.lane, wave = F.wave;
-    const int g = item & 31, b8 = item >> 5;
-    LAS bf16* WgT = (LAS bf16*)(F.lds + L5_WG); LAS bf16* VgT = (LAS bf16*)(F.lds + L5_VG); LAS bf16* Kc = (LAS bf16*)(F.lds + L5_KC);
-    LAS bf16* Us = (LAS bf16*)(F.lds + L5_U); LAS bf16* HS = (LAS bf16*)(F.lds + L5_HS); LAS float* HL = (LAS float*)(F.lds + L5_HL);
-    LAS float* Pre = (LAS float*)(F.lds + L5_PW); LAS float* Pim = Pre + 9 * 64;
-    LAS float* Cre = HL, * Cim = HL + 1024, * Bre = HL + 2048, * Bim = HL + 3072; LAS float* Ff = HL + 4096;
+__device__ __forceinline__ void s5_tables_item(Frame& F, int item) {
+    const int tid = F.tid, g = item >> 3, part = item & 7;
+    LAS float* Pre = (LAS float*)F.lds; LAS float* Pim = Pre + 9 * 64; LAS float* Ff = Pim + 9 * 64;
+    LAS float* Cre = Ff + 128, * Cim = Cre + 1024, * Bre = Cim + 1024, * Bim = Bre + 1024;
     if (tid < 64) { const int n = tid;
         const float a_re = F.in[8][g * S5N + n], a_im = F.in[9][g * S5N + n], dt = expf(F.in[10][g]);
         const float mag = expf(a_re * dt), ab_re = mag * cosf(a_im * dt), ab_im = mag * sinf(a_im * dt);
@@ -374,33 +383,58 @@
         { const int n = idx >> 4, c = idx & 15; const float br = F.in[11][(size_t)(g * S5N + n) * 16 + c], bi = F.in[12][(size_t)(g * S5N + n) * 16 + c], fr = Ff[n], fi = Ff[64 + n];
           Bre[n * 16 + c] = fr * br - fi * bi; Bim[n * 16 + c] = fr * bi + fi * br; } }
     __syncthreads();
-#pragma unroll 1
-    for (int i = 0; i < 4; ++i) { const int idx = tid + 512 * i, j = idx >> 8, c = (idx >> 4) & 15, cp = idx & 15; float acc = 0.f;
+    bf16* WG = (bf16*)(F.ws + WS_T5 + (size_t)g * T5_STRIDE); bf16* VG = (bf16*)(F.ws + WS_T5 + (size_t)g * T5_STRIDE + T5_VG); bf16* KC = (bf16*)(F.ws + WS_T5 + (size_t)g * T5_STRIDE + T5_KC);
+    if (tid < 256) { const int j = part, c = tid >> 4, cp = tid & 15; float acc = 0.f;
+#pragma unroll 4
         for (int n = 0; n < 64; ++n) { const float cr = Cre[c * 64 + n], ci = Cim[c * 64 + n], pr = Pre[j * 64 + n], pi = Pim[j * 64 + n];
             const float xr = cr * pr - ci * pi, xi = cr * pi + ci * pr; acc += xr * Bre[n * 16 + cp] - xi * Bim[n * 16 + cp]; }
-        Kc[idx] = (bf16)f2bf(acc); }
-    if (tid < 256) Kc[2048 + tid] = 0;
-#pragma unroll 4
-    for (int i = 0; i < 32; ++i) { const int idx = tid + 512 * i, np = idx >> 7, k = idx & 127, s = k >> 4, cp = k & 15, n = np & 63;
+        KC[j * 256 + tid] = (bf16)f2bf(acc);
+    } else if (part == 0) KC[2048 + tid - 256] = 0;
+#pragma unroll
+    for (int i = 0; i < 4; ++i) { const int idx = tid + 512 * i, np = 16 * part + (idx >> 7), k = idx & 127, s = k >> 4, cp = k & 15, n = np & 63;
         const float pr = Pre[(7 - s) * 64 + n], pi = Pim[(7 - s) * 64 + n], br = Bre[n * 16 + cp], bi = Bim[n * 16 + cp];
-        WgT[np * S5_LD + k] = (bf16)f2bf(np < 64 ? pr * br - pi * bi : pr * bi + pi * br); }
-#pragma unroll 4
-    for (int i = 0; i < 32; ++i) { const int idx = tid + 512 * i, col = idx >> 7, np = idx & 127, t = col >> 4, c = col & 15, n = np & 63;
+        WG[np * 128 + k] = (bf16)f2bf(np < 64 ? pr * br - pi * bi : pr * bi + pi * br); }
+#pragma unroll
+    for (int i = 0; i < 4; ++i) { const int idx = tid + 512 * i, col = 16 * part + (idx >> 7), np = idx & 127, t = col >> 4, c = col & 15, n = np & 63;
         const float pr = Pre[(t + 1) * 64 + n], pi = Pim[(t + 1) * 64 + n], cr = Cre[c * 64 + n], ci = Cim[c * 64 + n];
-        VgT[col * S5_LD + np] = (bf16)f2bf(np < 64 ? cr * pr - ci * pi : -(cr * pi + ci * pr)); }
-    __syncthreads();
-    if (MODE == 1) return;
-    const bf16* PB = (const bf16*)(F.ws + WS_PB); bf16* GY = (bf16*)(F.ws + WS_GY);
+        VG[col * 128 + np] = (bf16)f2bf(np < 64 ? cr * pr - ci * pi : -(cr * pi + ci * pr)); }
+    __syncthreads();
+}
+constexpr int L5_WG = 0, L5_VG = 34816, L5_KC = 69632, L5_U = 74240, L5_HS = 91648, L5_HL = 109056, L5_L8 = 141824;
+__device__ __forceinline__ void s5_item(Frame& F, int item) {
+    const int tid = F.tid, lane = F.lane, wave = F.wave;
+    const int g = item & 31, b8 = item >> 5;
+    LAS bf16* WgT = (LAS bf16*)(F.lds + L5_WG); LAS bf16* VgT = (LAS bf16*)(F.lds + L5_VG); LAS bf16* Kc = (LAS bf16*)(F.lds + L5_KC);
+    LAS bf16* Us = (LAS bf16*)(F.lds + L5_U); LAS bf16* HS = (LAS bf16*)(F.lds + L5_HS); LAS float* HL = (LAS float*)(F.lds + L5_HL); LAS float* L8 = (LAS float*)(F.lds + L5_L8);
+    LAS bf16* YS = (LAS bf16*)(F.lds + L5_HL);
+    const bf16* U5 = (const bf16*)(F.ws + WS_U5) + (size_t)g * MTOK * 16; bf16* GY = (bf16*)(F.ws + WS_GY) + (size_t)g * MTOK * 16;
+    { const bf16* WG = (const bf16*)(F.ws + WS_T5 + (size_t)g * T5_STRIDE); const bf16* VG = WG + T5_VG / 2; const bf16* KC = WG + T5_KC / 2;
+#pragma unroll
+      for (int i = 0; i < 4; ++i) { const int p = tid + 512 * i, r = p >> 4, kg = (p & 15) * 8; *(LAS v4u*)(WgT + r * S5_LD + kg) = *(const v4u*)(WG + r * 128 + kg); *(LAS v4u*)(VgT + r * S5_LD + kg) = *(const v4u*)(VG + r * 128 + kg); }
+      if (tid < 288) *(LAS v4u*)(Kc + tid * 8) = *(const v4u*)(KC + tid * 8); }
+    float qr[9], qi[9];
+    { const float a_re = F.in[8][g * S5N + lane], a_im = F.in[9][g * S5N + lane], dt = expf(F.in[10][g]);
+      const float mag = expf(a_re * dt); float p8r = mag * cosf(a_im * dt), p8i = mag * sinf(a_im * dt);
+#pragma unroll
+      for (int i = 0; i < 3; ++i) { const float t = p8r * p8r - p8i * p8i; p8i = 2.0f * p8r * p8i; p8r = t; }
+      qr[0] = 1.f; qi[0] = 0.f;
+#pragma unroll
+      for (int i = 1; i < 9; ++i) { qr[i] = qr[i - 1] * p8r - qi[i - 1] * p8i; qi[i] = qr[i - 1] * p8i + qi[i - 1] * p8r; } }
+    const float dl = F.in[15][g * 16 + (lane & 15)];
     const int rb = wave >> 2, cb = wave & 3, r32 = lane & 31, hh = lane >> 5;
     float h_re = 0.f, h_im = 0.f;
-    const float p8r = Pre[8 * 64 + lane], p8i = Pim[8 * 64 + lane];
-    const float dl = F.in[15][g * 16 + (lane & 15)];
+    float sre[2], sim[2];
+#pragma unroll
+    for (int i = 0; i < 2; ++i) { const size_t idx = (size_t)((16 * b8 + 2 * wave + i) * S5G + g) * S5N + lane; sre[i] = F.in[2][idx]; sim[i] = F.in[3][idx]; }
+    v4u un0, un1;
+    { const v4u* src = (const v4u*)(U5 + (size_t)(b8 * PB_T) * 16); un0 = src[tid]; un1 = src[tid + 512]; }
     for (int seg = 0; seg < 5; ++seg) {
         const bool samp = (seg == 4);
         const int tok0 = samp ? MP + 128 * b8 : b8 * PB_T + seg * 512;
-        const int ntok = samp ? 128 : 512;
-        if (tid < ntok) { const v4u* src = (const v4u*)(PB + (size_t)(tok0 + tid) * PBW + g * 16); const v4u a = src[0], b = src[1];
-            LAS v4u* dst = (LAS v4u*)(Us + (tid >> 3) * S5_LD + (tid & 7) * 16); dst[0] = a; dst[1] = b; }
+        { const int p0 = tid, p1 = tid + 512;
+          *(LAS v4u*)(Us + (p0 >> 4) * S5_LD + ((p0 >> 1) & 7) * 16 + (p0 & 1) * 8) = un0; *(LAS v4u*)(Us + (p1 >> 4) * S5_LD + ((p1 >> 1) & 7) * 16 + (p1 & 1) * 8) = un1;
+          if (seg < 3) { const v4u* src = (const v4u*)(U5 + (size_t)(b8 * PB_T + (seg + 1) * 512) * 16); un0 = src[tid]; un1 = src[tid + 512]; }
+          else if (seg == 3) { const v4u* src = (const v4u*)(U5 + (size_t)(MP + 128 * b8) * 16); if (tid < 256) un0 = src[tid]; } }
         __syncthreads();
         { f32x16 acc = {};
 #pragma unroll
@@ -409,22 +443,32 @@
 #pragma unroll
           for (int r = 0; r < 16; ++r) HL[(32 * rb + (r & 3) + 8 * (r >> 2) + 4 * hh) * 128 + 32 * cb + r32] = acc[r]; }
         __syncthreads();
-        if (wave == 0) {
-            if (!samp) {
-#pragma unroll 8
-                for (int c = 0; c < 64; ++c) { const float xr = HL[c * 128 + lane], xi = HL[c * 128 + 64 + lane];
-                    HS[c * S5_LD + lane] = (bf16)f2bf(h_re); HS[c * S5_LD + 64 + lane] = (bf16)f2bf(h_im);
-                    const float nr = p8r * h_re - p8i * h_im + xr, ni = p8r * h_im + p8i * h_re + xi; h_re = nr; h_im = ni; }
-                if (seg == 3) { F.out[O_PRE + (size_t)(b8 * S5G + g) * S5N + lane] = h_re; F.out[O_PIM + (size_t)(b8 * S5G + g) * S5N + lane] = h_im; }
-            } else {
-#pragma unroll 4
-                for (int r = 0; r < 16; ++r) { const size_t idx = (size_t)((16 * b8 + r) * S5G + g) * S5N + lane; const float sr = F.in[2][idx], si = F.in[3][idx];
-                    HS[r * S5_LD + lane] = (bf16)f2bf(sr); HS[r * S5_LD + 64 + lane] = (bf16)f2bf(si);
-                    F.out[O_SRE + idx] = p8r * sr - p8i * si + HL[r * 128 + lane]; F.out[O_SIM + idx] = p8r * si + p8i * sr + HL[r * 128 + 64 + lane]; }
-            }
+        if (!samp) {
+            float xr[8], xi[8], lr[9], li[9];
+#pragma unroll
+            for (int i = 0; i < 8; ++i) { xr[i] = HL[(8 * wave + i) * 128 + lane]; xi[i] = HL[(8 * wave + i) * 128 + 64 + lane]; }
+            lr[0] = 0.f; li[0] = 0.f;
+#pragma unroll
+            for (int i = 0; i < 8; ++i) { lr[i + 1] = qr[1] * lr[i] - qi[1] * li[i] + xr[i]; li[i + 1] = qr[1] * li[i] + qi[1] * lr[i] + xi[i]; }
+            L8[wave * 128 + lane] = lr[8]; L8[wave * 128 + 64 + lane] = li[8];
+            __syncthreads();
+            float cr = h_re, ci = h_im, mr = h_re, mi = h_im;
+#pragma unroll
+            for (int w = 0; w < 8; ++w) { const float tr = L8[w * 128 + lane], ti = L8[w * 128 + 64 + lane];
+                const float nr = qr[8] * cr - qi[8] * ci + tr, ni = qr[8] * ci + qi[8] * cr + ti; cr = nr; ci = ni; if (w + 1 == wave) { mr = cr; mi = ci; } }
+            h_re = cr; h_im = ci;
+#pragma unroll
+            for (int i = 0; i < 8; ++i) { const float sr = lr[i] + qr[i] * mr - qi[i] * mi, si = li[i] + qr[i] * mi + qi[i] * mr;
+                HS[(8 * wave + i) * S5_LD + lane] = (bf16)f2bf(sr); HS[(8 * wave + i) * S5_LD + 64 + lane] = (bf16)f2bf(si); }
+            if (seg == 3 && wave == 0) { F.out[O_PRE + (size_t)(b8 * S5G + g) * S5N + lane] = h_re; F.out[O_PIM + (size_t)(b8 * S5G + g) * S5N + lane] = h_im; }
+        } else {
+#pragma unroll
+            for (int i = 0; i < 2; ++i) { const int r = 2 * wave + i; const size_t idx = (size_t)((16 * b8 + r) * S5G + g) * S5N + lane;
+                HS[r * S5_LD + lane] = (bf16)f2bf(sre[i]); HS[r * S5_LD + 64 + lane] = (bf16)f2bf(sim[i]);
+                F.out[O_SRE + idx] = qr[1] * sre[i] - qi[1] * sim[i] + HL[r * 128 + lane]; F.out[O_SIM + idx] = qr[1] * sim[i] + qi[1] * sre[i] + HL[r * 128 + 64 + lane]; }
         }
         __syncthreads();
-        if (MODE != 2 && !(samp && rb == 1)) { f32x16 acc = {};
+        if (!(samp && rb == 1)) { f32x16 acc = {};
             const int tl = 2 * cb + ((lane >> 4) & 1), c = lane & 15;
 #pragma unroll
             for (int s = 0; s < 8; ++s) if (s <= 2 * cb + 1) { const int j = tl - s, jj = j < 0 ? 8 : j;
@@ -435,9 +479,12 @@
                 acc = __builtin_amdgcn_mfma_f32_32x32x16_bf16(a, b, acc, 0, 0, 0); }
 #pragma unroll
             for (int r = 0; r < 16; ++r) { const int row = 32 * rb + (r & 3) + 8 * (r >> 2) + 4 * hh;
-                if (!samp || row < 16) { const float u = bf2f(Us[row * S5_LD + tl * 16 + c]); const float y = acc[r] + dl * u;
-                    GY[(size_t)(tok0 + row * 8 + tl) * S5W + g * 16 + c] = (bf16)f2bf(gelu_tanh(y)); } }
+                const float u = bf2f(Us[row * S5_LD + tl * 16 + c]); YS[row * 128 + 32 * cb + r32] = (bf16)f2bf(gelu_tanh(acc[r] + dl * u)); }
         }
+        __syncthreads();
+        { v4u* dst = (v4u*)(GY + (size_t)tok0 * 16);
+          if (!samp) { dst[tid] = *(const LAS v4u*)(YS + tid * 8); dst[tid + 512] = *(const LAS v4u*)(YS + (tid + 512) * 8); }
+          else if (tid < 256) dst[tid] = *(const LAS v4u*)(YS + tid * 8); }
         __syncthreads();
     }
 }
@@ -726,11 +773,11 @@
     if (IN(0)) { p0_prologue(F); } SEAM(0);
     if (IN(1)) {
         pg8::Gemm g{XN, (const bf16*)(F.ws + WS_WIN), MTOK, INC, DM}; pg8::StaticOrder S; S.init(MTOK, INC, F.G, F.bid);
-        EpiIn E{PB, FZ};
+        EpiIn E{PB, FZ, (bf16*)(F.ws + WS_U5)};
         pg8::gemm_phase<EpiIn, pg8::StaticOrder, true, true>(F.lds, g, S, E);
     } SEAM(1);
     if (IN(2)) {
-        for (int it = F.bid; it < 256; it += F.G) { s5_fast_item<0>(F, it); __syncthreads(); }
+        for (int it = F.bid; it < 256; it += F.G) s5_item(F, it);
         for (int it = F.bid; it < 1024; it += F.G) hgA_item(F, it);
         for (int it = F.bid; it < SB_B * HH; it += F.G) hgrn_sample_item(F, it);
     } SEAM(2);
@@ -738,7 +785,7 @@
     if (IN(4)) {
         pg8::Gemm g{GY, (const bf16*)(F.ws + WS_WGLU), MTOK, S5W, S5W}; pg8::StaticOrder S; S.init(MTOK, S5W, F.G, F.bid);
         EpiGlu E{GY, MIX};
-        pg8::gemm_phase<EpiGlu, pg8::StaticOrder, true, true>(F.lds, g, S, E);
+        pg8::gemm_phase<EpiGlu, pg8::StaticOrder, true, true, true>(F.lds, g, S, E);
         __syncthreads();
         gu32* ctr = (gu32*)(F.ws + WS_CTL) + CW_QUEUE; volatile LAS int* slot = (volatile LAS int*)(F.lds + MISC_OFF + 64);
         for (;;) { if (F.tid == 0) *slot = (int)__hip_atomic_fetch_add(ctr, 1u, RLX_AGENT); __syncthreads(); const int it = *slot; if (it >= 1024) break; hgC_item(F, it); }
```

Result: faster. 759.2 us (-4.8%).
